# Kernel optimization log

Measured on AMD Instinct MI355X. Metric: run time of the kernel, lower is better.

Reference implementation:

```python
"""One inference step of a 1-layer hybrid streaming encoder (parallel head groups, Hymba-style).

Layer (post-norm, DeepNorm):
  h   = x @ w_in                       (one combined projection, columns split between groups)
  A   = gated DeltaNet group           (short causal conv on q/k/v, per-head decay, gated rmsnorm)
  B   = differential attention group   (two softmax maps per head, learned lambda, rotary, subln)
  x   = LN(alpha * x + concat(A, B) @ w_o)
  x   = LN(alpha * x + ConvGLU(x))     (up-proj -> causal depthwise conv (width 3) -> SiLU gate -> down)
All token mixing is chunk-causal with CHUNK = 64 (attention: block-causal chunk mask;
recurrence / convolutions: per-frame causal).

Inputs:
  x_prompt        (BATCH, SEQ, D_MODEL)       first SEQ frames of BATCH new streams, positions 0..SEQ-1
  x_sample        (DEC_BATCH, DEC_SEQ, D_MODEL) next frames of running streams, positions PAST_LEN..
  cache_k         (DEPTH, DEC_BATCH, PAST_LEN, DIFF_HEADS, 2*DIFF_DH)  rotated [k1|k2] rows
  cache_v         (DEPTH, DEC_BATCH, PAST_LEN, DIFF_HEADS, DIFF_DV)
  state_gdn       (DEPTH, DEC_BATCH, GDN_HEADS, GDN_DK, GDN_DV)        delta-rule matrix state
  state_conv_qkv  (DEPTH, DEC_BATCH, GDN_CONV-1, GDN_QKV)              last pre-conv q/k/v rows
  state_conv_ffn  (DEPTH, DEC_BATCH, FFN_CONV-1, 2*D_FF)               last up-projected rows
  then the weights (leading DEPTH axis).
Output tuple:
  (y_prompt        (BATCH, SEQ, D_MODEL),
   y_sample        (DEC_BATCH, DEC_SEQ, D_MODEL),
   k_prompt        (DEPTH, BATCH, SEQ, DIFF_HEADS, 2*DIFF_DH),
   v_prompt        (DEPTH, BATCH, SEQ, DIFF_HEADS, DIFF_DV),
   gdn_prompt      (DEPTH, BATCH, GDN_HEADS, GDN_DK, GDN_DV),
   conv_qkv_prompt (DEPTH, BATCH, GDN_CONV-1, GDN_QKV),
   conv_ffn_prompt (DEPTH, BATCH, FFN_CONV-1, 2*D_FF),
   k_sample        (DEPTH, DEC_BATCH, DEC_SEQ, DIFF_HEADS, 2*DIFF_DH),
   v_sample        (DEPTH, DEC_BATCH, DEC_SEQ, DIFF_HEADS, DIFF_DV),
   gdn_sample      (DEPTH, DEC_BATCH, GDN_HEADS, GDN_DK, GDN_DV),
   conv_qkv_sample (DEPTH, DEC_BATCH, GDN_CONV-1, GDN_QKV),
   conv_ffn_sample (DEPTH, DEC_BATCH, FFN_CONV-1, 2*D_FF))
"""
import math
import jax, jax.numpy as jnp
from jax import lax

D_MODEL = 1024
BATCH = 4
SEQ = 8192
DEPTH = 1
DEC_BATCH = 8
DEC_SEQ = 32
PAST_LEN = 4096

CHUNK = 64
GDN_HEADS = 4
GDN_DK = 128
GDN_DV = 128
GDN_CONV = 4
DIFF_HEADS = 4
DIFF_DH = 64
DIFF_DV = 2 * DIFF_DH
ROPE_THETA = 10000.0
Q_BLOCK = 128
D_FF = 2816
FFN_CONV = 3
LN_EPS = 1e-5
RMS_EPS = 1e-6
NEG_INF = -1e30

GDN_QK = GDN_HEADS * GDN_DK
GDN_V = GDN_HEADS * GDN_DV
GDN_QKV = 2 * GDN_QK + GDN_V
DIFF_QK = DIFF_HEADS * 2 * DIFF_DH
DIFF_V = DIFF_HEADS * DIFF_DV
D_IN = GDN_QKV + GDN_V + 2 * GDN_HEADS + 2 * DIFF_QK + DIFF_V
D_MIX = GDN_V + DIFF_V
DEEPNORM_ALPHA = (2 * DEPTH) ** 0.25
DEEPNORM_BETA = (8 * DEPTH) ** -0.25


def layer_norm(x, g, b):
    xf = x.astype(jnp.float32)
    mu = jnp.mean(xf, -1, keepdims=True)
    var = jnp.mean(jnp.square(xf - mu), -1, keepdims=True)
    return ((xf - mu) * lax.rsqrt(var + LN_EPS) * g + b).astype(x.dtype)


def rms_norm(x, w):
    xf = x.astype(jnp.float32)
    return (xf * lax.rsqrt(jnp.mean(xf * xf, -1, keepdims=True) + RMS_EPS) * w).astype(x.dtype)


def l2norm(x):
    xf = x.astype(jnp.float32)
    return (xf * lax.rsqrt(jnp.sum(xf * xf, -1, keepdims=True) + 1e-6)).astype(x.dtype)


def causal_dwconv(x, buf, w):
    width = w.shape[0]
    T = x.shape[1]
    xp = jnp.concatenate([buf.astype(x.dtype), x], axis=1)
    y = sum(xp[:, j:j + T] * w[j] for j in range(width))
    return y, xp[:, T:]


def rope(x, pos):
    half = DIFF_DH // 2
    inv = ROPE_THETA ** (-jnp.arange(half, dtype=jnp.float32) * (2.0 / DIFF_DH))
    ang = pos.astype(jnp.float32)[:, None] * inv[None, :]
    cos = jnp.cos(ang)[:, None, None, :]
    sin = jnp.sin(ang)[:, None, None, :]
    xf = x.astype(jnp.float32)
    x1, x2 = xf[..., :half], xf[..., half:]
    return jnp.concatenate([x1 * cos - x2 * sin, x2 * cos + x1 * sin], -1).astype(x.dtype)


def gdn_chunked(q, k, v, g, beta, s0, chunk):
    """Gated delta rule, exact per-token recurrence evaluated in chunks of `chunk` frames.
    S_t = exp(g_t) S_{t-1};  S_t += k_t beta_t (v_t - S_t^T k_t)^T;  o_t = S_t^T q_t / sqrt(dk)
    q,k [B,T,H,Dk] (l2-normalised), v [B,T,H,Dv], g/beta [B,T,H], s0 [B,H,Dk,Dv]."""
    f32 = jnp.float32
    B, T, H, Dk = q.shape
    Dv = v.shape[-1]
    N = T // chunk

    def split(t):
        t = t.astype(f32).reshape(B, N, chunk, H, *t.shape[3:])
        return jnp.moveaxis(t, (1, 3), (0, 2))

    qc = split(q) * (Dk ** -0.5)
    kc = split(k)
    vc = split(v)
    bc = split(beta)
    gc = jnp.cumsum(split(g), axis=-1)
    idx = jnp.arange(chunk)
    incl = idx[:, None] >= idx[None, :]
    decay = jnp.exp(jnp.where(incl, gc[..., :, None] - gc[..., None, :], -jnp.inf))
    kb = kc * bc[..., None]
    a_low = jnp.where(idx[:, None] > idx[None, :],
                      jnp.einsum('nbhid,nbhjd->nbhij', kb, kc) * decay, 0.0)
    eye = jnp.eye(chunk, dtype=f32)
    t_inv = lax.linalg.triangular_solve(eye + a_low, jnp.broadcast_to(eye, a_low.shape),
                                        left_side=True, lower=True, unit_diagonal=True)
    u = t_inv @ (vc * bc[..., None])
    w = t_inv @ (kb * jnp.exp(gc)[..., None])
    qk = jnp.einsum('nbhid,nbhjd->nbhij', qc, kc) * decay

    def step(S, xs):
        q_i, k_i, u_i, w_i, g_i, qk_i = xs
        v_new = u_i - w_i @ S
        o_i = (q_i * jnp.exp(g_i)[..., None]) @ S + qk_i @ v_new
        g_last = g_i[..., -1:]
        S = S * jnp.exp(g_last)[..., None] + jnp.einsum(
            'bhcd,bhce->bhde', k_i * jnp.exp(g_last - g_i)[..., None], v_new)
        return S, o_i

    S, o = lax.scan(step, s0.astype(f32), (qc, kc, u, w, gc, qk))
    o = jnp.moveaxis(o, (0, 2), (1, 3)).reshape(B, T, H, Dv)
    return o.astype(v.dtype), S.astype(s0.dtype)


def diff_attention(q, k, v, q_pos, k_pos, lam):
    """Differential attention with block-causal chunk mask, swept over query blocks.
    q [B,Tq,H,2,Dh], k [B,Tk,H,2,Dh], v [B,Tk,H,Dv] -> [B,Tq,H,Dv]"""
    B, Tq = q.shape[:2]
    nqb = max(Tq // Q_BLOCK, 1)
    bq = Tq // nqb
    qb = jnp.moveaxis(q.reshape(B, nqb, bq, *q.shape[2:]), 1, 0)
    pb = q_pos.reshape(nqb, bq)
    k_chunk = k_pos // CHUNK
    scale = DIFF_DH ** -0.5

    def block(args):
        qi, pi = args
        mask = k_chunk[None, :] <= (pi // CHUNK)[:, None]
        s = jnp.einsum('bqhmd,bkhmd->bhmqk', qi, k).astype(jnp.float32) * scale
        p = jax.nn.softmax(jnp.where(mask, s, NEG_INF), axis=-1)
        a = p[:, :, 0] - lam * p[:, :, 1]
        return jnp.einsum('bhqk,bkhd->bqhd', a.astype(v.dtype), v)

    o = lax.map(block, (qb, pb))
    return jnp.moveaxis(o, 0, 1).reshape(B, Tq, *o.shape[3:])


def trunk_layer(x, pos, k_past, v_past, s0, conv_qkv_buf, conv_ffn_buf, p, lam_init):
    f32 = jnp.float32
    B, T, _ = x.shape
    h = x @ p["w_in"]
    o1 = GDN_QKV
    o2 = o1 + GDN_V
    o3 = o2 + GDN_HEADS
    o4 = o3 + GDN_HEADS
    o5 = o4 + DIFF_QK
    o6 = o5 + DIFF_QK
    qkv_a, gate_a, a_a, b_a = h[..., :o1], h[..., o1:o2], h[..., o2:o3], h[..., o3:o4]
    q_b, k_b, v_b = h[..., o4:o5], h[..., o5:o6], h[..., o6:]

    qkv_c, new_conv_qkv = causal_dwconv(qkv_a, conv_qkv_buf, p["gdn_conv_w"])
    qkv_c = jax.nn.silu(qkv_c)
    qa = l2norm(qkv_c[..., :GDN_QK].reshape(B, T, GDN_HEADS, GDN_DK))
    ka = l2norm(qkv_c[..., GDN_QK:2 * GDN_QK].reshape(B, T, GDN_HEADS, GDN_DK))
    va = qkv_c[..., 2 * GDN_QK:].reshape(B, T, GDN_HEADS, GDN_DV)
    g = -jnp.exp(p["gdn_a_log"].astype(f32)) * jax.nn.softplus(
        a_a.astype(f32) + p["gdn_dt_bias"].astype(f32))
    beta = jax.nn.sigmoid(b_a.astype(f32))
    chunk = CHUNK if T % CHUNK == 0 else T
    oa, s_new = gdn_chunked(qa, ka, va, g, beta, s0, chunk)
    oa = rms_norm(oa, p["gdn_norm_w"]) * jax.nn.silu(gate_a.reshape(B, T, GDN_HEADS, GDN_DV))

    qd = rope(q_b.reshape(B, T, DIFF_HEADS, 2, DIFF_DH), pos)
    kd = rope(k_b.reshape(B, T, DIFF_HEADS, 2, DIFF_DH), pos)
    vd = v_b.reshape(B, T, DIFF_HEADS, DIFF_DV)
    new_k = kd.reshape(B, T, DIFF_HEADS, 2 * DIFF_DH)
    if k_past is None:
        k_all, v_all, k_pos = kd, vd, pos
    else:
        past = k_past.shape[1]
        k_all = jnp.concatenate(
            [k_past.reshape(B, past, DIFF_HEADS, 2, DIFF_DH).astype(kd.dtype), kd], axis=1)
        v_all = jnp.concatenate([v_past.astype(vd.dtype), vd], axis=1)
        k_pos = jnp.concatenate([jnp.arange(past, dtype=pos.dtype), pos])
    lv = p["diff_lambda"].astype(f32)
    lam = jnp.exp(jnp.sum(lv[0] * lv[1])) - jnp.exp(jnp.sum(lv[2] * lv[3])) + lam_init
    ob = diff_attention(qd, k_all, v_all, pos, k_pos, lam)
    ob = rms_norm(ob, p["diff_subln_w"]) * (1.0 - lam_init)

    mix = jnp.concatenate([oa.reshape(B, T, GDN_V), ob.reshape(B, T, DIFF_V).astype(oa.dtype)],
                          axis=-1) @ p["w_o"]
    x = layer_norm(DEEPNORM_ALPHA * x + mix, p["ln1_g"], p["ln1_b"])

    u, new_conv_ffn = causal_dwconv(x @ p["w_up"], conv_ffn_buf, p["ffn_conv_w"])
    u = u + p["ffn_conv_b"]
    y = (jax.nn.silu(u[..., :D_FF]) * u[..., D_FF:]) @ p["w_down"]
    x = layer_norm(DEEPNORM_ALPHA * x + y, p["ln2_g"], p["ln2_b"])
    return x, new_k, vd, s_new, new_conv_qkv, new_conv_ffn


def setup_inputs(seed: int = 0) -> dict:
    key = jax.random.key(seed)
    ks = jax.random.split(key, 26)
    f32 = jnp.float32

    def nrm(k, shape, s):
        return jax.random.normal(k, shape, f32) * s

    L = DEPTH
    dt = jnp.exp(jax.random.uniform(ks[10], (L, GDN_HEADS), f32, math.log(1e-3), math.log(1e-1)))
    return {
        "x_prompt": nrm(ks[0], (BATCH, SEQ, D_MODEL), 1.0),
        "x_sample": nrm(ks[1], (DEC_BATCH, DEC_SEQ, D_MODEL), 1.0),
        "cache_k": nrm(ks[2], (L, DEC_BATCH, PAST_LEN, DIFF_HEADS, 2 * DIFF_DH), 1.0),
        "cache_v": nrm(ks[3], (L, DEC_BATCH, PAST_LEN, DIFF_HEADS, DIFF_DV), 1.0),
        "state_gdn": nrm(ks[4], (L, DEC_BATCH, GDN_HEADS, GDN_DK, GDN_DV), 0.5),
        "state_conv_qkv": nrm(ks[5], (L, DEC_BATCH, GDN_CONV - 1, GDN_QKV), 1.0),
        "state_conv_ffn": nrm(ks[6], (L, DEC_BATCH, FFN_CONV - 1, 2 * D_FF), 1.0),
        "w_in": nrm(ks[7], (L, D_MODEL, D_IN), D_MODEL ** -0.5),
        "gdn_conv_w": nrm(ks[8], (L, GDN_CONV, GDN_QKV), GDN_CONV ** -0.5),
        "gdn_a_log": jnp.log(jax.random.uniform(ks[9], (L, GDN_HEADS), f32, 1.0, 16.0)),
        "gdn_dt_bias": dt + jnp.log(-jnp.expm1(-dt)),
        "gdn_norm_w": 1.0 + nrm(ks[11], (L, GDN_DV), 0.02),
        "diff_lambda": nrm(ks[12], (L, 4, DIFF_DH), 0.1),
        "diff_subln_w": 1.0 + nrm(ks[13], (L, DIFF_DV), 0.02),
        "w_o": nrm(ks[14], (L, D_MIX, D_MODEL), D_MIX ** -0.5 * DEEPNORM_BETA),
        "ln1_g": 1.0 + nrm(ks[15], (L, D_MODEL), 0.02),
        "ln1_b": nrm(ks[16], (L, D_MODEL), 0.02),
        "w_up": nrm(ks[17], (L, D_MODEL, 2 * D_FF), D_MODEL ** -0.5),
        "ffn_conv_w": nrm(ks[18], (L, FFN_CONV, 2 * D_FF), FFN_CONV ** -0.5),
        "ffn_conv_b": nrm(ks[19], (L, 2 * D_FF), 0.02),
        "w_down": nrm(ks[20], (L, D_FF, D_MODEL), D_FF ** -0.5 * DEEPNORM_BETA),
        "ln2_g": 1.0 + nrm(ks[21], (L, D_MODEL), 0.02),
        "ln2_b": nrm(ks[22], (L, D_MODEL), 0.02),
    }


def reference(x_prompt, x_sample, cache_k, cache_v, state_gdn, state_conv_qkv, state_conv_ffn,
              w_in, gdn_conv_w, gdn_a_log, gdn_dt_bias, gdn_norm_w, diff_lambda, diff_subln_w,
              w_o, ln1_g, ln1_b, w_up, ffn_conv_w, ffn_conv_b, w_down, ln2_g, ln2_b):
    Bp, Tp, _ = x_prompt.shape
    Ts = x_sample.shape[1]
    past = cache_k.shape[2]
    pos_p = jnp.arange(Tp, dtype=jnp.int32)
    pos_s = past + jnp.arange(Ts, dtype=jnp.int32)
    xp, xs = x_prompt, x_sample
    outs_p, outs_s = [], []
    for l in range(DEPTH):
        p = {"w_in": w_in[l], "gdn_conv_w": gdn_conv_w[l], "gdn_a_log": gdn_a_log[l],
             "gdn_dt_bias": gdn_dt_bias[l], "gdn_norm_w": gdn_norm_w[l],
             "diff_lambda": diff_lambda[l], "diff_subln_w": diff_subln_w[l], "w_o": w_o[l],
             "ln1_g": ln1_g[l], "ln1_b": ln1_b[l], "w_up": w_up[l], "ffn_conv_w": ffn_conv_w[l],
             "ffn_conv_b": ffn_conv_b[l], "w_down": w_down[l], "ln2_g": ln2_g[l], "ln2_b": ln2_b[l]}
        lam_init = 0.8 - 0.6 * math.exp(-0.3 * l)
        s0_p = jnp.zeros((Bp, GDN_HEADS, GDN_DK, GDN_DV), jnp.float32)
        cq0_p = jnp.zeros((Bp, GDN_CONV - 1, GDN_QKV), xp.dtype)
        cf0_p = jnp.zeros((Bp, FFN_CONV - 1, 2 * D_FF), xp.dtype)
        xp, kp, vp, sp, cqp, cfp = trunk_layer(xp, pos_p, None, None, s0_p, cq0_p, cf0_p, p, lam_init)
        xs, ksn, vsn, ssn, cqs, cfs = trunk_layer(xs, pos_s, cache_k[l], cache_v[l], state_gdn[l],
                                                  state_conv_qkv[l], state_conv_ffn[l], p, lam_init)
        outs_p.append((kp, vp, sp, cqp, cfp))
        outs_s.append((ksn, vsn, ssn, cqs, cfs))

    def stk(outs, i):
        return jnp.stack([o[i] for o in outs])

    return (xp, xs,
            stk(outs_p, 0), stk(outs_p, 1), stk(outs_p, 2), stk(outs_p, 3), stk(outs_p, 4),
            stk(outs_s, 0), stk(outs_s, 1), stk(outs_s, 2), stk(outs_s, 3), stk(outs_s, 4))
```

## Files before the change

### kernel.hip

```cpp
#include <hip/hip_runtime.h>
#include <hip/hip_cooperative_groups.h>
#include <cstdio>
namespace cg = cooperative_groups;
#ifndef GREP_WHICH
#define GREP_WHICH 0
#endif
#ifndef AREP
#define AREP 1
#endif
#ifndef SREP
#define SREP 1
#endif

typedef unsigned short bf16_t;
typedef short bf16x8 __attribute__((ext_vector_type(8)));
typedef short s16x4 __attribute__((ext_vector_type(4)));
typedef float f32x4 __attribute__((ext_vector_type(4)));
typedef float f32x16 __attribute__((ext_vector_type(16)));
typedef unsigned u32x4 __attribute__((ext_vector_type(4)));
typedef unsigned u32x2 __attribute__((ext_vector_type(2)));
#define DI __device__ __forceinline__

constexpr int D = 1024, TP = 8192, BP = 4, MP = BP * TP, BS = 8, TS = 32, MS = BS * TS, M = MP + MS, PAST = 4096;
constexpr int DIN = 3592, NH1 = 3584, DFF = 2816, NUP = 2 * DFF;
constexpr int TKS = 4160;
constexpr int NITEM = BP * 128 * 4 + BS * 4;
constexpr int ITEM_B = 90112;
constexpr int LDS_BYTES = 160 * 1024;
constexpr float ALPHA = 1.189207115002721f;
constexpr float LAM_INIT = 0.2f;

constexpr size_t O_Y = 0, O_KP = 33816576, O_VP = 50593792, O_GP = 67371008, O_CQP = 67633152, O_CFP = 67651584,
                 O_KS = 67696640, O_VS = 67827712, O_GS = 67958784, O_CQS = 68483072, O_CFS = 68519936, O_END = 68610048;

constexpr size_t al256(size_t x) { return (x + 255) & ~(size_t)255; }
constexpr size_t WS_CTL = 0;
constexpr size_t WS_ROPE = 4096;
constexpr size_t WS_AB = WS_ROPE + (size_t)8192 * 32 * 8;
constexpr size_t WS_DL = WS_AB + (size_t)M * 8 * 4;
constexpr size_t WS_WIN = al256(WS_DL + NITEM * 4);
constexpr size_t WS_WO = WS_WIN + (size_t)NH1 * D * 2;
constexpr size_t WS_WUP = WS_WO + (size_t)D * D * 2;
constexpr size_t WS_WDN = WS_WUP + (size_t)NUP * D * 2;
constexpr size_t WS_R1 = al256(WS_WDN + (size_t)D * DFF * 2);
constexpr size_t R1_SIZE = (size_t)NITEM * ITEM_B;
constexpr size_t WS_R2 = al256(WS_R1 + R1_SIZE);
constexpr size_t WS_R3 = al256(WS_R2 + (size_t)M * 1536 * 2);
constexpr size_t WS_R4 = WS_R3 + (size_t)M * 512 * 2;
constexpr size_t WS_R5 = al256(WS_R4 + (size_t)M * 512 * 2);
constexpr size_t KROWS = (size_t)MP + (size_t)BS * TKS;
constexpr size_t WS_R6 = al256(WS_R5 + KROWS * 512 * 2);
constexpr size_t VT_S_OFF = (size_t)BP * 4 * 128 * TP;
constexpr size_t WS_END = al256(WS_R6 + (VT_S_OFF + (size_t)BS * 4 * 128 * TKS) * 2);
constexpr size_t WS_CS1 = WS_END;
constexpr size_t WS_CS2 = WS_CS1 + (size_t)MS * NH1 * 4;
constexpr size_t WS_CS3 = WS_CS2 + (size_t)MS * D * 4;
constexpr size_t WS_CS4 = WS_CS3 + (size_t)MS * NUP * 4;
constexpr size_t WS_BAR = WS_CS4 + (size_t)MS * D * 4;
constexpr size_t WS_END2 = WS_BAR + 16384;
static_assert((size_t)M * DFF * 2 <= R1_SIZE, "GT must fit R1");
static_assert(WS_END2 <= (size_t)536870912, "workspace too large");

struct Params {
    const float *x_p, *x_s, *cache_k, *cache_v, *state_gdn, *state_cq, *state_cf;
    const float *w_in, *gdn_conv_w, *a_log, *dt_bias, *gdn_norm_w, *diff_lambda, *subln_w, *w_o, *ln1_g, *ln1_b, *w_up,
        *ffn_conv_w, *ffn_conv_b, *w_down, *ln2_g, *ln2_b;
    float* out; unsigned char* ws;
    int phase_lo, phase_hi;
};

extern __shared__ __attribute__((aligned(16))) unsigned char dyn_smem[];

typedef __bf16 bf16x2_t __attribute__((ext_vector_type(2)));
typedef float f32x2 __attribute__((ext_vector_type(2)));
DI unsigned pk2(float lo, float hi) { f32x2 v = {lo, hi}; bf16x2_t b = __builtin_convertvector(v, bf16x2_t); return __builtin_bit_cast(unsigned, b); }
DI bf16_t f2bf(float x) { return (bf16_t)(pk2(x, 0.f) & 0xffffu); }
DI float bf2f(bf16_t b) { return __uint_as_float(((unsigned)b) << 16); }
DI float bflo(unsigned u) { return __uint_as_float(u << 16); }
DI float bfhi(unsigned u) { return __uint_as_float(u & 0xffff0000u); }
DI float silu(float x) { return x / (1.f + __expf(-x)); }
DI int opaque_tid() { int t = threadIdx.x; asm volatile("" : "+v"(t)); return t; }
DI float wave_sum(float v) {
#pragma unroll
    for (int o = 1; o < 64; o <<= 1) v += __shfl_xor(v, o);
    return v;
}
DI const float* xrow_ptr(const Params& p, int row) { return row < MP ? p.x_p + (size_t)row * D : p.x_s + (size_t)(row - MP) * D; }

template <int MODE> DI int srccol(int n) {
    if (MODE == 1) {
        if (n < 2048) return n;
        return n + 8;
    }
    if (MODE == 2) { const int pn = n >> 8, j = n & 255; return j < 128 ? 128 * pn + j : DFF + 128 * pn + (j - 128); }
    return n;
}
struct TrItem { const float* W; bf16_t* WT; int K, N, k0, n0, mode; };
DI TrItem tr_decode(const Params& p, int it) {
    constexpr int I_IN = 16 * 56, I_O = 16 * 16, I_UP = 16 * 88;
    unsigned char* ws = p.ws; TrItem t; int r = it;
    if (r < I_IN) { t.W = p.w_in; t.WT = (bf16_t*)(ws + WS_WIN); t.K = D; t.N = DIN; t.k0 = (r / 56) * 64; t.n0 = (r % 56) * 64; t.mode = 1; return t; } r -= I_IN;
    if (r < I_O) { t.W = p.w_o; t.WT = (bf16_t*)(ws + WS_WO); t.K = D; t.N = D; t.k0 = (r / 16) * 64; t.n0 = (r % 16) * 64; t.mode = 0; return t; } r -= I_O;
    if (r < I_UP) { t.W = p.w_up; t.WT = (bf16_t*)(ws + WS_WUP); t.K = D; t.N = NUP; t.k0 = (r / 88) * 64; t.n0 = (r % 88) * 64; t.mode = 2; return t; } r -= I_UP;
    t.W = p.w_down; t.WT = (bf16_t*)(ws + WS_WDN); t.K = DFF; t.N = D; t.k0 = (r / 16) * 64; t.n0 = (r % 16) * 64; t.mode = 0; return t;
}
DI void tr_load(const TrItem& t, float (&v)[8]) {
    const int tid = threadIdx.x, n = t.n0 + (tid & 63);
    const int sc = t.mode == 1 ? (n < 2048 ? n : n + 8) : (t.mode == 2 ? srccol<2>(n) : n);
#pragma unroll
    for (int i = 0; i < 8; ++i) v[i] = t.W[(size_t)(t.k0 + (tid >> 6) + 8 * i) * t.N + sc];
}
DI void phase_prep(const Params& p) {
    const int tid = threadIdx.x, lane = tid & 63, wave = tid >> 6, nb = gridDim.x, bid = blockIdx.x;
    unsigned char* ws = p.ws;
    if (bid == 0 && tid < 64) {
        unsigned* ctl = (unsigned*)(ws + WS_CTL);
        float a = p.diff_lambda[lane] * p.diff_lambda[64 + lane], b = p.diff_lambda[128 + lane] * p.diff_lambda[192 + lane];
        a = wave_sum(a); b = wave_sum(b);
        if (lane == 0) { ctl[0] = 0u; ((float*)ctl)[1] = expf(a) - expf(b) + LAM_INIT; }
    }
    {
        constexpr int NT = 16 * 56 + 16 * 16 + 16 * 88 + 44 * 16;
        float* lds = (float*)dyn_smem;
        float v[8];
        TrItem cur = tr_decode(p, bid < NT ? bid : 0);
        if (bid < NT) tr_load(cur, v);
        for (int it = bid; it < NT; it += nb) {
            float nv[8]; TrItem nx = cur;
            if (it + nb < NT) { nx = tr_decode(p, it + nb); tr_load(nx, nv); }
#pragma unroll
            for (int i = 0; i < 8; ++i) lds[((tid >> 6) + 8 * i) * 65 + (tid & 63)] = v[i];
            __syncthreads();
#pragma unroll
            for (int i = 0; i < 8; ++i) { const int nn = (tid >> 6) + 8 * i, kk = tid & 63; cur.WT[(size_t)(cur.n0 + nn) * cur.K + cur.k0 + kk] = f2bf(lds[kk * 65 + nn]); }
            __syncthreads();
#pragma unroll
            for (int i = 0; i < 8; ++i) v[i] = nv[i];
            cur = nx;
        }
    }
    {
        float2* rope = (float2*)(ws + WS_ROPE);
        for (int idx = bid * 512 + tid; idx < 8192 * 32; idx += nb * 512) {
            const int pos = idx >> 5, d = idx & 31;
            const double inv = exp(-(double)d * (9.210340371976184 / 32.0));
            double a = (double)pos * inv;
            a -= 6.283185307179586 * rint(a * 0.15915494309189535);
            const float af = (float)a;
            rope[idx] = make_float2(__cosf(af), __sinf(af));
        }
    }
    {
        float* w8 = (float*)dyn_smem;
        __syncthreads();
        for (int i = tid; i < 1024 * 8; i += 512) w8[i] = p.w_in[(size_t)(i >> 3) * DIN + 2048 + (i & 7)];
        __syncthreads();
        bf16_t* XB = (bf16_t*)(ws + WS_R1);
        float* AB = (float*)(ws + WS_AB);
        f32x4 cv[4];
        {
            const int row = bid * 8 + wave;
            if (row < M) { const float* xr = xrow_ptr(p, row);
#pragma unroll
                for (int j = 0; j < 4; ++j) cv[j] = *(const f32x4*)(xr + lane * 4 + 256 * j); }
        }
        for (int row = bid * 8 + wave; row < M; row += nb * 8) {
            f32x4 nvx[4];
            if (row + nb * 8 < M) { const float* xn = xrow_ptr(p, row + nb * 8);
#pragma unroll
                for (int j = 0; j < 4; ++j) nvx[j] = *(const f32x4*)(xn + lane * 4 + 256 * j); }
            float acc[8];
#pragma unroll
            for (int c = 0; c < 8; ++c) acc[c] = 0.f;
#pragma unroll
            for (int j = 0; j < 4; ++j) {
                const int k0 = lane * 4 + 256 * j;
                const f32x4 v = cv[j];
                u32x2 o; o.x = pk2(v.x, v.y); o.y = pk2(v.z, v.w);
                *(u32x2*)(XB + (size_t)row * D + k0) = o;
#pragma unroll
                for (int e = 0; e < 4; ++e) {
                    const f32x4 wa = *(const f32x4*)(w8 + (k0 + e) * 8), wb = *(const f32x4*)(w8 + (k0 + e) * 8 + 4);
                    const float xv = v[e];
                    acc[0] += xv * wa.x; acc[1] += xv * wa.y; acc[2] += xv * wa.z; acc[3] += xv * wa.w;
                    acc[4] += xv * wb.x; acc[5] += xv * wb.y; acc[6] += xv * wb.z; acc[7] += xv * wb.w;
                }
            }
#pragma unroll
            for (int c = 0; c < 8; ++c) acc[c] = wave_sum(acc[c]);
            if (lane == 0) { *(f32x4*)(AB + (size_t)row * 8) = (f32x4){acc[0], acc[1], acc[2], acc[3]}; *(f32x4*)(AB + (size_t)row * 8 + 4) = (f32x4){acc[4], acc[5], acc[6], acc[7]}; }
#pragma unroll
            for (int j = 0; j < 4; ++j) cv[j] = nvx[j];
        }
        __syncthreads();
    }
    {
        bf16_t* KALL = (bf16_t*)(ws + WS_R5);
        const int nchunk = BS * TKS * 64;
        for (int c0 = bid * 512 + tid; c0 < nchunk; c0 += nb * 512 * 4) {
            f32x4 v0[4], v1[4]; int st[4]; size_t dsto[4];
#pragma unroll
            for (int u = 0; u < 4; ++u) {
                const int c = c0 + u * nb * 512;
                st[u] = 0;
                if (c < nchunk) {
                    const int col8 = c & 63, r = c >> 6, b = r / TKS, pp = r % TKS;
                    dsto[u] = ((size_t)MP + (size_t)b * TKS + pp) * 512 + col8 * 8;
                    if (pp < PAST) { const float* sp = p.cache_k + ((size_t)(b * PAST + pp) * 512 + col8 * 8); v0[u] = *(const f32x4*)sp; v1[u] = *(const f32x4*)(sp + 4); st[u] = 1; }
                    else if (pp >= PAST + TS) st[u] = 2;
                }
            }
#pragma unroll
            for (int u = 0; u < 4; ++u) {
                if (st[u] == 1) { u32x4 o; o.x = pk2(v0[u].x, v0[u].y); o.y = pk2(v0[u].z, v0[u].w); o.z = pk2(v1[u].x, v1[u].y); o.w = pk2(v1[u].z, v1[u].w); *(u32x4*)(KALL + dsto[u]) = o; }
                else if (st[u] == 2) *(u32x4*)(KALL + dsto[u]) = (u32x4){0u, 0u, 0u, 0u};
            }
        }
    }
    {
        bf16_t* VTS = (bf16_t*)(ws + WS_R6) + VT_S_OFF;
        bf16_t* t = (bf16_t*)dyn_smem;
        f32x4 cvv[4];
        auto ldv = [&](int it, f32x4 (&v)[4]) {
            const int blk = it % 65, bh = it / 65, b = bh >> 2, h = bh & 3;
            if (blk < 64) {
#pragma unroll
                for (int i = 0; i < 4; ++i) { const int id = tid + 512 * i, key = id >> 5, c4 = id & 31;
                    v[i] = *(const f32x4*)(p.cache_v + ((size_t)(b * PAST + blk * 64 + key) * 512 + h * 128 + c4 * 4)); }
            }
        };
        if (bid < BS * 4 * 65) ldv(bid, cvv);
        for (int it = bid; it < BS * 4 * 65; it += nb) {
            const int blk = it % 65, bh = it / 65;
            f32x4 nvv[4];
            if (it + nb < BS * 4 * 65) ldv(it + nb, nvv);
            if (blk < 64) {
                __syncthreads();
#pragma unroll
                for (int i = 0; i < 4; ++i) {
                    const int id = tid + 512 * i, key = id >> 5, c4 = id & 31;
                    const f32x4 v = cvv[i];
                    bf16_t* d = t + key * 130 + c4 * 4;
                    *(unsigned*)d = pk2(v.x, v.y); *(unsigned*)(d + 2) = pk2(v.z, v.w);
                }
                __syncthreads();
                const int dv = tid >> 2, part = tid & 3;
                unsigned o[8];
#pragma unroll
                for (int i = 0; i < 8; ++i) { const int k0 = part * 16 + 2 * i; o[i] = (unsigned)t[k0 * 130 + dv] | ((unsigned)t[(k0 + 1) * 130 + dv] << 16); }
                bf16_t* dst = VTS + ((size_t)(bh * 128 + dv) * TKS + blk * 64 + part * 16);
                *(u32x4*)dst = (u32x4){o[0], o[1], o[2], o[3]}; *(u32x4*)(dst + 8) = (u32x4){o[4], o[5], o[6], o[7]};
            } else {
                if (tid < 128) { bf16_t* dst = VTS + ((size_t)(bh * 128 + tid) * TKS + PAST + TS);
#pragma unroll
                    for (int i = 0; i < 4; ++i) *(u32x4*)(dst + 8 * i) = (u32x4){0u, 0u, 0u, 0u}; }
            }
#pragma unroll
            for (int i = 0; i < 4; ++i) cvv[i] = nvv[i];
        }
        __syncthreads();
    }
}

constexpr int BM = 256, BK = 64, HALF = 128, NXCD = 8, WGM = 8, HT = HALF * BK;
DI void stage_rc(int b, int& R, int& C) {
    const int st = b / 1024, sb = b % 1024, swz = sb ^ (((sb >> 9) & 1) << 5);
    R = (st >> 1) * 16 + swz / 64; C = (st & 1) * 32 + (swz % 64) / 2;
}
DI int lds_byte(int r, int c) {
    const int st = (r >> 4) * 2 + (c >> 5), rr = r & 15, cc = c & 31, ob = rr * 64 + cc * 2;
    return st * 1024 + (ob ^ (((ob >> 9) & 1) << 5));
}

#define SHM ((bf16_t*)dyn_smem)
#define SA(b, h) (SHM + ((b) * 2 + (h)) * HT)
#define SB(b, h) (SHM + (4 + (b) * 2 + (h)) * HT)
#define STAGE(P, BASE, br, kt) do { const bf16_t* _gb = (BASE) + ((long)(br) * K + (long)(kt) * BK); \
      __builtin_amdgcn_global_load_lds((const unsigned*)(_gb + so0), (unsigned*)((char*)(P) + threadIdx.x * 16), 16, 0, 0); \
      __builtin_amdgcn_global_load_lds((const unsigned*)(_gb + 64 * K + so0), (unsigned*)((char*)(P) + threadIdx.x * 16 + 8192), 16, 0, 0); } while (0)
#define LDA(dst, b, h) for (int m = 0; m < 4; ++m) for (int k = 0; k < 2; ++k) \
    dst[m][k] = *reinterpret_cast<const bf16x8*>((char*)SA(b, h) + lds_byte(wr * 64 + m * 16 + fr, k * 32 + fq * 8))
#define LDB(dst, b, h) for (int n = 0; n < 2; ++n) for (int k = 0; k < 2; ++k) \
    dst[n][k] = *reinterpret_cast<const bf16x8*>((char*)SB(b, h) + lds_byte(wc * 32 + n * 16 + fr, k * 32 + fq * 8))
#define MMA(ai, bj, At, Bt_) do { __builtin_amdgcn_s_setprio(1); \
    for (int m = 0; m < 4; ++m) for (int n = 0; n < 2; ++n) for (int k = 0; k < 2; ++k) \
      acc[ai][bj][m][n] = __builtin_amdgcn_mfma_f32_16x16x32_bf16(At[m][k], Bt_[n][k], acc[ai][bj][m][n], 0, 0, 0); \
    __builtin_amdgcn_s_setprio(0); } while (0)
#define WAIT_V(n) asm volatile("s_waitcnt vmcnt(" #n ")" ::: "memory")
#define WAIT_L(n) asm volatile("s_waitcnt lgkmcnt(" #n ")" ::: "memory")
#define BAR __builtin_amdgcn_s_barrier()
#define SCHED __builtin_amdgcn_sched_barrier(0)

template <int K> DI void gemm_tile(const bf16_t* __restrict__ A, const bf16_t* __restrict__ Bt, const int brow, const int bcol, f32x4 (&acc)[2][2][4][2]) {
    const int wid = threadIdx.x >> 6, lane = threadIdx.x & 63, wr = wid >> 2, wc = wid & 3, fr = lane & 15, fq = lane >> 4;
    unsigned so0;
    { int _r, _c; stage_rc(threadIdx.x * 16, _r, _c); so0 = (unsigned)(_r * K + _c); }
#pragma unroll
    for (int a = 0; a < 2; ++a)
#pragma unroll
        for (int b = 0; b < 2; ++b)
#pragma unroll
            for (int m = 0; m < 4; ++m)
#pragma unroll
                for (int n = 0; n < 2; ++n) acc[a][b][m][n] = (f32x4){0.f, 0.f, 0.f, 0.f};
    bf16x8 At[4][2], B0[2][2], B1[2][2];
    constexpr int nt = K / BK;
    STAGE(SB(0, 0), Bt, bcol, 0); STAGE(SA(0, 0), A, brow, 0);
    STAGE(SB(0, 1), Bt, bcol + HALF, 0); STAGE(SA(0, 1), A, brow + HALF, 0);
    if (wr == 1) BAR;
    WAIT_V(4); BAR;
    STAGE(SB(1, 0), Bt, bcol, 1); STAGE(SA(1, 0), A, brow, 1); STAGE(SB(1, 1), Bt, bcol + HALF, 1);
    WAIT_V(6); BAR;
    for (int t = 0; t < nt - 2; t += 2) {
        LDB(B0, 0, 0); SCHED; LDA(At, 0, 0); STAGE(SA(1, 1), A, brow + HALF, t + 1);
        WAIT_L(8); BAR; WAIT_L(0); MMA(0, 0, At, B0); BAR; SCHED;
        LDB(B1, 0, 1); STAGE(SB(0, 0), Bt, bcol, t + 2);
        BAR; WAIT_L(0); MMA(0, 1, At, B1); BAR;
        LDA(At, 0, 1); STAGE(SA(0, 0), A, brow, t + 2);
        BAR; WAIT_L(0); MMA(1, 0, At, B0); BAR; SCHED;
        STAGE(SB(0, 1), Bt, bcol + HALF, t + 2);
        WAIT_V(6); BAR; MMA(1, 1, At, B1); BAR;
        LDB(B0, 1, 0); SCHED; LDA(At, 1, 0); STAGE(SA(0, 1), A, brow + HALF, t + 2);
        WAIT_L(8); BAR; WAIT_L(0); MMA(0, 0, At, B0); BAR; SCHED;
        LDB(B1, 1, 1); STAGE(SB(1, 0), Bt, bcol, t + 3);
        BAR; WAIT_L(0); MMA(0, 1, At, B1); BAR;
        LDA(At, 1, 1); STAGE(SA(1, 0), A, brow, t + 3);
        BAR; WAIT_L(0); MMA(1, 0, At, B0); BAR; SCHED;
        STAGE(SB(1, 1), Bt, bcol + HALF, t + 3);
        WAIT_V(6); BAR; MMA(1, 1, At, B1); BAR;
    }
    { LDB(B0, 0, 0); LDA(At, 0, 0); STAGE(SA(1, 1), A, brow + HALF, nt - 1);
      BAR; WAIT_L(0); MMA(0, 0, At, B0); BAR;
      LDB(B1, 0, 1); BAR; WAIT_L(0); MMA(0, 1, At, B1); BAR;
      LDA(At, 0, 1); WAIT_V(4); BAR; WAIT_L(0); MMA(1, 0, At, B0); MMA(1, 1, At, B1); BAR; }
    { LDB(B0, 1, 0); LDA(At, 1, 0); WAIT_V(2); BAR; WAIT_L(0); MMA(0, 0, At, B0); BAR;
      LDB(B1, 1, 1); WAIT_V(0); BAR; WAIT_L(0); MMA(0, 1, At, B1); BAR;
      LDA(At, 1, 1); BAR; WAIT_L(0); MMA(1, 0, At, B0); MMA(1, 1, At, B1); BAR; }
    if (wr == 0) BAR;
}

DI void tile_of(int L, int nM, int nN, int& pm, int& pn) {
    const int nwg = nM * nN; int wgid = L;
    { const int q = nwg / NXCD, r = nwg % NXCD, xcd = wgid % NXCD, off = wgid / NXCD; wgid = (xcd < r ? xcd * (q + 1) : r * (q + 1) + (xcd - r) * q) + off; }
    const int nig = WGM * nN, gid = wgid / nig, fm = gid * WGM, gsz = min(nM - fm, WGM);
    pm = fm + ((wgid % nig) % gsz); pn = (wgid % nig) / gsz;
}

constexpr int CST = 260;
DI void stage_half(const f32x4 (&acc)[2][2][4][2], const int ai) {
    const int tid_ = opaque_tid(), wid = tid_ >> 6, lane = tid_ & 63, wr = wid >> 2, wc = wid & 3, fr = lane & 15, fq = lane >> 4;
    float* base = (float*)dyn_smem + (wr * 64 + fq * 4) * CST + wc * 32 + fr;
#pragma unroll
    for (int m = 0; m < 4; ++m)
#pragma unroll
        for (int j = 0; j < 4; ++j)
#pragma unroll
            for (int bj = 0; bj < 2; ++bj)
#pragma unroll
                for (int n = 0; n < 2; ++n) base[(m * 16 + j) * CST + bj * 128 + n * 16] = ai == 0 ? acc[0][bj][m][n][j] : acc[1][bj][m][n][j];
}
#define CT ((const float*)dyn_smem)

DI void epi_in_half(const Params& p, int pm, int pn, int ai) {
    unsigned char* ws = p.ws;
    const int tid = opaque_tid(), brow = pm * BM + ai * 128, bcol = pn * BM;
    const bool samp = pm == 128;
    if (pn < 8) {
        bf16_t* dst = pn < 6 ? (bf16_t*)(ws + WS_R2) : (bf16_t*)(ws + WS_R3);
        const int ld = pn < 6 ? 1536 : 512, c0 = pn < 6 ? bcol : bcol - 1536;
#pragma unroll 4
        for (int i = 0; i < 16; ++i) {
            const int id = tid + 512 * i, r = id >> 6, c4 = (id & 63) * 4, row = brow + r;
            const f32x4 v = *(const f32x4*)(CT + r * CST + c4);
            u32x2 o; o.x = pk2(v.x, v.y); o.y = pk2(v.z, v.w);
            *(u32x2*)(dst + (size_t)row * ld + c0 + c4) = o;
            if (pn < 6) {
                if (!samp) { const int t = row & (TP - 1); if (t >= TP - 3) *(f32x4*)(p.out + O_CQP + (size_t)((row >> 13) * 3 + t - (TP - 3)) * 1536 + c0 + c4) = v; }
                else { const int rr = row - MP, t = rr & 31; if (t >= TS - 3) *(f32x4*)(p.out + O_CQS + (size_t)((rr >> 5) * 3 + t - (TS - 3)) * 1536 + c0 + c4) = v; }
            }
        }
        return;
    }
    if (pn < 12) {
        const bool isq = pn < 10;
        const float* rope = (const float*)(ws + WS_ROPE);
        bf16_t* QB = (bf16_t*)(ws + WS_R4); bf16_t* KALL = (bf16_t*)(ws + WS_R5);
        const float qs = 0.125f * 1.4426950408889634f;
#pragma unroll 2
        for (int i = 0; i < 8; ++i) {
            const int id = tid + 512 * i, r = id >> 5, q = id & 31, hl = q >> 4, map = (q >> 3) & 1, d4 = (q & 7) * 4, row = brow + r;
            const int cl = hl * 128 + map * 64 + d4, col = ((pn & 1) * 2 + hl) * 128 + map * 64 + d4;
            const f32x4 x1 = *(const f32x4*)(CT + r * CST + cl), x2 = *(const f32x4*)(CT + r * CST + cl + 32);
            int pos; size_t krow; float* kout;
            if (!samp) { pos = row & (TP - 1); krow = row; kout = p.out + O_KP + (size_t)row * 512; }
            else { const int rr = row - MP; pos = PAST + (rr & 31); krow = (size_t)MP + (size_t)(rr >> 5) * TKS + pos; kout = p.out + O_KS + (size_t)rr * 512; }
            const f32x4 t0 = *(const f32x4*)(rope + (size_t)(pos * 32 + d4) * 2), t1 = *(const f32x4*)(rope + (size_t)(pos * 32 + d4) * 2 + 4);
            const f32x4 cs = (f32x4){t0.x, t0.z, t1.x, t1.z}, sn = (f32x4){t0.y, t0.w, t1.y, t1.w};
            const f32x4 y1 = x1 * cs - x2 * sn, y2 = x2 * cs + x1 * sn;
            if (isq) {
                u32x2 o1, o2; o1.x = pk2(y1.x * qs, y1.y * qs); o1.y = pk2(y1.z * qs, y1.w * qs); o2.x = pk2(y2.x * qs, y2.y * qs); o2.y = pk2(y2.z * qs, y2.w * qs);
                *(u32x2*)(QB + (size_t)row * 512 + col) = o1; *(u32x2*)(QB + (size_t)row * 512 + col + 32) = o2;
            } else {
                *(f32x4*)(kout + col) = y1; *(f32x4*)(kout + col + 32) = y2;
                u32x2 o1, o2; o1.x = pk2(y1.x, y1.y); o1.y = pk2(y1.z, y1.w); o2.x = pk2(y2.x, y2.y); o2.y = pk2(y2.z, y2.w);
                *(u32x2*)(KALL + krow * 512 + col) = o1; *(u32x2*)(KALL + krow * 512 + col + 32) = o2;
            }
        }
        return;
    }
    {
        bf16_t* VT = (bf16_t*)(ws + WS_R6);
#pragma unroll 4
        for (int i = 0; i < 16; ++i) {
            const int id = tid + 512 * i, r = id >> 6, c4 = (id & 63) * 4, row = brow + r, col = (pn & 1) * 256 + c4;
            const f32x4 v = *(const f32x4*)(CT + r * CST + c4);
            float* vout = samp ? p.out + O_VS + (size_t)(row - MP) * 512 + col : p.out + O_VP + (size_t)row * 512 + col;
            *(f32x4*)vout = v;
        }
#pragma unroll 1
        for (int i = 0; i < 2; ++i) {
            const int id = tid + 512 * i, rg = id >> 6, c4 = (id & 63) * 4, row0 = brow + rg * 8;
            f32x4 v[8];
#pragma unroll
            for (int e = 0; e < 8; ++e) v[e] = *(const f32x4*)(CT + (rg * 8 + e) * CST + c4);
#pragma unroll
            for (int e = 0; e < 4; ++e) {
                const int colg = (pn & 1) * 256 + c4 + e, head = colg >> 7, dv = colg & 127;
                u32x4 o; o.x = pk2(v[0][e], v[1][e]); o.y = pk2(v[2][e], v[3][e]); o.z = pk2(v[4][e], v[5][e]); o.w = pk2(v[6][e], v[7][e]);
                bf16_t* d;
                if (samp) { const int rr = row0 - MP; d = VT + VT_S_OFF + ((size_t)(((rr >> 5) * 4 + head) * 128 + dv) * TKS + PAST + (rr & 31)); }
                else d = VT + ((size_t)(((row0 >> 13) * 4 + head) * 128 + dv) * TP + (row0 & (TP - 1)));
                *(u32x4*)d = o;
            }
        }
    }
}

template <int WHICH> DI void epi_res_half(const Params& p, int pm, int pn, int ai) {
    const int tid = opaque_tid(), brow = pm * BM + ai * 128, bcol = pn * BM;
#pragma unroll 4
    for (int i = 0; i < 16; ++i) {
        const int id = tid + 512 * i, r = id >> 6, c4 = (id & 63) * 4, row = brow + r;
        const f32x4 v = *(const f32x4*)(CT + r * CST + c4);
        float* o = p.out + O_Y + (size_t)row * D + bcol + c4;
        const float* rs = WHICH == 0 ? xrow_ptr(p, row) + bcol + c4 : o;
        const f32x4 x = *(const f32x4*)rs;
        *(f32x4*)o = x * ALPHA + v;
    }
}

constexpr int UST = 264;
DI void epi_up(const Params& p, const f32x4 (&acc)[2][2][4][2], int pm, int pn) {
    unsigned char* ws = p.ws;
    bf16_t* U = (bf16_t*)dyn_smem;
    float* BND = (float*)(ws + WS_R5);
    const bool samp = pm == 128;
    const int brow = pm * BM, tid = opaque_tid();
    {
        const int wid = tid >> 6, lane = tid & 63, wr = wid >> 2, wc = wid & 3, fr = lane & 15, fq = lane >> 4;
        bf16_t* base = U + (wr * 64 + fq * 4) * UST + wc * 32 + fr;
#pragma unroll
        for (int ai = 0; ai < 2; ++ai)
#pragma unroll
            for (int m = 0; m < 4; ++m)
#pragma unroll
                for (int j = 0; j < 4; ++j)
#pragma unroll
                    for (int bj = 0; bj < 2; ++bj)
#pragma unroll
                        for (int n = 0; n < 2; ++n) base[(ai * 128 + m * 16 + j) * UST + bj * 128 + n * 16] = f2bf(acc[ai][bj][m][n][j]);
    }
    __syncthreads();
    {
        const int nb = samp ? 32 * 256 : 4 * 256;
        for (int id = tid; id < nb; id += 512) {
            const int cl = id & 255, q = id >> 8;
            const int oc = (cl >> 7) * DFF + 128 * pn + (cl & 127);
            int rr, bslot, u;
            if (!samp) { bslot = q; rr = q < 2 ? q : 252 + q; u = pm; }
            else { bslot = q & 3; rr = (q >> 2) * 32 + (bslot < 2 ? bslot : 28 + bslot); u = 128 + (q >> 2); }
            const float v = bf2f(U[rr * UST + cl]);
            BND[((size_t)u * 4 + bslot) * NUP + oc] = v;
            if (bslot >= 2) {
                if (samp) p.out[O_CFS + (size_t)((q >> 2) * 2 + bslot - 2) * NUP + oc] = v;
                else if ((pm & 31) == 31) p.out[O_CFP + (size_t)((pm >> 5) * 2 + bslot - 2) * NUP + oc] = v;
            }
        }
    }
    {
        const int c = tid & 127, rs = tid >> 7, cg_ = 128 * pn + c, cv_ = DFF + 128 * pn + c;
        const float wg0 = p.ffn_conv_w[cg_], wg1 = p.ffn_conv_w[NUP + cg_], wg2 = p.ffn_conv_w[2 * NUP + cg_], bg = p.ffn_conv_b[cg_];
        const float wv0 = p.ffn_conv_w[cv_], wv1 = p.ffn_conv_w[NUP + cv_], wv2 = p.ffn_conv_w[2 * NUP + cv_], bv = p.ffn_conv_b[cv_];
        bf16_t* GT = (bf16_t*)(ws + WS_R1);
        const int r0 = rs * 64;
        float g1 = 0.f, g2 = 0.f, v1 = 0.f, v2 = 0.f;
        if (r0 >= 2) { g1 = bf2f(U[(r0 - 2) * UST + c]); g2 = bf2f(U[(r0 - 1) * UST + c]); v1 = bf2f(U[(r0 - 2) * UST + 128 + c]); v2 = bf2f(U[(r0 - 1) * UST + 128 + c]); }
#pragma unroll 4
        for (int r = r0; r < r0 + 64; ++r) {
            const float g3 = bf2f(U[r * UST + c]), v3 = bf2f(U[r * UST + 128 + c]);
            const bool skip = samp ? ((r & 31) < 2) : (r < 2);
            if (!skip) {
                const float cg2 = wg0 * g1 + wg1 * g2 + wg2 * g3 + bg, cv2 = wv0 * v1 + wv1 * v2 + wv2 * v3 + bv;
                GT[(size_t)(brow + r) * DFF + 128 * pn + c] = f2bf(silu(cg2) * cv2);
            }
            g1 = g2; g2 = g3; v1 = v2; v2 = v3;
        }
    }
}

template <int K> DI void skinny_gemm(const bf16_t* __restrict__ A, const bf16_t* __restrict__ Bt, float* __restrict__ C, const int N) {
    const int tid = opaque_tid(), lane = tid & 63, w = __builtin_amdgcn_readfirstlane(tid >> 6), fr = lane & 15, fq = lane >> 4;
    float* red = (float*)dyn_smem;
    constexpr int KW = K / 8, NKS = KW / 32;
    const int ntile = 8 * (N / 32);
    for (int t = blockIdx.x; t < ntile; t += gridDim.x) {
        const int rm = t & 7, cn = t >> 3;
        const bf16_t* ap = A + (size_t)(32 * rm + fr) * K + w * KW + 8 * fq;
        const bf16_t* bp = Bt + (size_t)(32 * cn + fr) * K + w * KW + 8 * fq;
        f32x4 acc[2][2];
#pragma unroll
        for (int i = 0; i < 2; ++i)
#pragma unroll
            for (int j = 0; j < 2; ++j) acc[i][j] = (f32x4){0.f, 0.f, 0.f, 0.f};
#pragma unroll 4
        for (int ks = 0; ks < NKS; ++ks) {
            const bf16x8 a0 = *(const bf16x8*)(ap + ks * 32), a1 = *(const bf16x8*)(ap + (size_t)16 * K + ks * 32);
            const bf16x8 b0 = *(const bf16x8*)(bp + ks * 32), b1 = *(const bf16x8*)(bp + (size_t)16 * K + ks * 32);
            acc[0][0] = __builtin_amdgcn_mfma_f32_16x16x32_bf16(a0, b0, acc[0][0], 0, 0, 0);
            acc[0][1] = __builtin_amdgcn_mfma_f32_16x16x32_bf16(a0, b1, acc[0][1], 0, 0, 0);
            acc[1][0] = __builtin_amdgcn_mfma_f32_16x16x32_bf16(a1, b0, acc[1][0], 0, 0, 0);
            acc[1][1] = __builtin_amdgcn_mfma_f32_16x16x32_bf16(a1, b1, acc[1][1], 0, 0, 0);
        }
        __syncthreads();
#pragma unroll
        for (int i = 0; i < 2; ++i)
#pragma unroll
            for (int j = 0; j < 2; ++j)
#pragma unroll
                for (int e = 0; e < 4; ++e) red[(w * 32 + 16 * i + 4 * fq + e) * 33 + 16 * j + fr] = acc[i][j][e];
        __syncthreads();
#pragma unroll
        for (int o2 = 0; o2 < 2; ++o2) {
            const int o = tid + 512 * o2, r = o >> 5, c = o & 31;
            float sum = 0.f;
#pragma unroll
            for (int ww = 0; ww < 8; ++ww) sum += red[(ww * 32 + r) * 33 + c];
            C[(size_t)(32 * rm + r) * N + 32 * cn + c] = sum;
        }
    }
    __syncthreads();
}

template <int WHICH> DI void gemm_phase(const Params& p) {
    unsigned char* ws = p.ws;
    const bf16_t* A; const bf16_t* Bt; int N; constexpr int K = WHICH == 4 ? DFF : D; float* CS;
    if (WHICH == 1) { A = (const bf16_t*)(ws + WS_R1); Bt = (const bf16_t*)(ws + WS_WIN); N = NH1; CS = (float*)(ws + WS_CS1); }
    else if (WHICH == 2) { A = (const bf16_t*)(ws + WS_R2); Bt = (const bf16_t*)(ws + WS_WO); N = D; CS = (float*)(ws + WS_CS2); }
    else if (WHICH == 3) { A = (const bf16_t*)(ws + WS_R3); Bt = (const bf16_t*)(ws + WS_WUP); N = NUP; CS = (float*)(ws + WS_CS3); }
    else { A = (const bf16_t*)(ws + WS_R1); Bt = (const bf16_t*)(ws + WS_WDN); N = D; CS = (float*)(ws + WS_CS4); }
    skinny_gemm<K>(A + (size_t)MP * K, Bt, CS, N);
    const int nM = MP / BM, nN = N / BM, ntile = nM * nN;
    for (int L0 = blockIdx.x; L0 < ntile * (WHICH == GREP_WHICH ? 2 : 1); L0 += gridDim.x) {
        const int L = L0 % ntile;
        int pm, pn; tile_of(L, nM, nN, pm, pn);
        f32x4 acc[2][2][4][2];
        gemm_tile<K>(A, Bt, pm * BM, pn * BM, acc);
        if (WHICH == 3) epi_up(p, acc, pm, pn);
        else {
#pragma unroll
            for (int ai = 0; ai < 2; ++ai) {
                stage_half(acc, ai);
                __syncthreads();
                if (WHICH == 1) epi_in_half(p, pm, pn, ai);
                else if (WHICH == 2) epi_res_half<0>(p, pm, pn, ai);
                else epi_res_half<1>(p, pm, pn, ai);
                __syncthreads();
            }
        }
        __syncthreads();
    }
}

template <int WHICH> DI void ln_phase(const Params& p) {
    const int lane = threadIdx.x & 63, wave = threadIdx.x >> 6;
    const float* g = WHICH == 0 ? p.ln1_g : p.ln2_g; const float* b = WHICH == 0 ? p.ln1_b : p.ln2_b;
    bf16_t* X1B = (bf16_t*)(p.ws + WS_R3);
    f32x4 gv[4], bv[4];
#pragma unroll
    for (int j = 0; j < 4; ++j) { gv[j] = *(const f32x4*)(g + lane * 4 + 256 * j); bv[j] = *(const f32x4*)(b + lane * 4 + 256 * j); }
    for (int row = blockIdx.x * 8 + wave; row < M; row += gridDim.x * 8) {
        float* xr = p.out + O_Y + (size_t)row * D;
        f32x4 v[4]; float s = 0.f;
        if (row < MP) {
#pragma unroll
            for (int j = 0; j < 4; ++j) v[j] = *(const f32x4*)(xr + lane * 4 + 256 * j);
        } else {
            const float* rs = WHICH == 0 ? p.x_s + (size_t)(row - MP) * D : xr;
            const float* cs = (const float*)(p.ws + (WHICH == 0 ? WS_CS2 : WS_CS4)) + (size_t)(row - MP) * D;
#pragma unroll
            for (int j = 0; j < 4; ++j) v[j] = *(const f32x4*)(rs + lane * 4 + 256 * j) * ALPHA + *(const f32x4*)(cs + lane * 4 + 256 * j);
        }
#pragma unroll
        for (int j = 0; j < 4; ++j) s += (v[j].x + v[j].y) + (v[j].z + v[j].w);
        const float mean = wave_sum(s) * (1.f / D); float s2 = 0.f;
#pragma unroll
        for (int j = 0; j < 4; ++j) { v[j] = v[j] - mean; s2 += (v[j].x * v[j].x + v[j].y * v[j].y) + (v[j].z * v[j].z + v[j].w * v[j].w); }
        const float rstd = rsqrtf(wave_sum(s2) * (1.f / D) + 1e-5f);
#pragma unroll
        for (int j = 0; j < 4; ++j) {
            const f32x4 o = v[j] * rstd * gv[j] + bv[j];
            *(f32x4*)(xr + lane * 4 + 256 * j) = o;
            if (WHICH == 0) { u32x2 q; q.x = pk2(o.x, o.y); q.y = pk2(o.z, o.w); *(u32x2*)(X1B + (size_t)row * D + lane * 4 + 256 * j) = q; }
        }
    }
}

DI void fixup_phase(const Params& p) {
    const float* BND = (const float*)(p.ws + WS_R5);
    bf16_t* GT = (bf16_t*)(p.ws + WS_R1);
    {
        const float* CS3 = (const float*)(p.ws + WS_CS3);
        for (int idx = blockIdx.x * 512 + threadIdx.x; idx < MS * DFF; idx += gridDim.x * 512) {
            const int c = idx % DFF, r = idx / DFF, b = r >> 5, t = r & 31, ng = (c >> 7) * 256 + (c & 127), nv = ng + 128;
            float g[3], v[3];
#pragma unroll
            for (int k = 0; k < 3; ++k) {
                const int tt = t - 2 + k;
                if (tt >= 0) { g[k] = CS3[(size_t)(b * 32 + tt) * NUP + ng]; v[k] = CS3[(size_t)(b * 32 + tt) * NUP + nv]; }
                else { g[k] = p.state_cf[(size_t)(b * 2 + 2 + tt) * NUP + c]; v[k] = p.state_cf[(size_t)(b * 2 + 2 + tt) * NUP + DFF + c]; }
            }
            const float cg2 = p.ffn_conv_w[c] * g[0] + p.ffn_conv_w[NUP + c] * g[1] + p.ffn_conv_w[2 * NUP + c] * g[2] + p.ffn_conv_b[c];
            const float cv2 = p.ffn_conv_w[DFF + c] * v[0] + p.ffn_conv_w[NUP + DFF + c] * v[1] + p.ffn_conv_w[2 * NUP + DFF + c] * v[2] + p.ffn_conv_b[DFF + c];
            GT[((size_t)MP + r) * DFF + c] = f2bf(silu(cg2) * cv2);
            if (t >= 30) { p.out[O_CFS + (size_t)(b * 2 + t - 30) * NUP + c] = g[2]; p.out[O_CFS + (size_t)(b * 2 + t - 30) * NUP + DFF + c] = v[2]; }
        }
    }
    const int total = 128 * 2 * DFF;
    for (int idx = blockIdx.x * 512 + threadIdx.x; idx < total; idx += gridDim.x * 512) {
        const int c = idx % DFF, q = idx / DFF, r = q & 1, u = q >> 1;
        const float* cur = BND + (size_t)u * 4 * NUP;
        float pg[2], pv[2];
        if (u < 128) {
            if ((u & 31) == 0) { pg[0] = pg[1] = pv[0] = pv[1] = 0.f; }
            else { const float* pr = BND + (size_t)(u - 1) * 4 * NUP; pg[0] = pr[2 * NUP + c]; pg[1] = pr[3 * NUP + c]; pv[0] = pr[2 * NUP + DFF + c]; pv[1] = pr[3 * NUP + DFF + c]; }
        } else { const float* st = p.state_cf + (size_t)(u - 128) * 2 * NUP; pg[0] = st[c]; pg[1] = st[NUP + c]; pv[0] = st[DFF + c]; pv[1] = st[NUP + DFF + c]; }
        const float cg0 = cur[c], cg1 = cur[NUP + c], cv0 = cur[DFF + c], cv1 = cur[NUP + DFF + c];
        const float wg0 = p.ffn_conv_w[c], wg1 = p.ffn_conv_w[NUP + c], wg2 = p.ffn_conv_w[2 * NUP + c], bg = p.ffn_conv_b[c];
        const float wv0 = p.ffn_conv_w[DFF + c], wv1 = p.ffn_conv_w[NUP + DFF + c], wv2 = p.ffn_conv_w[2 * NUP + DFF + c], bv = p.ffn_conv_b[DFF + c];
        float g, v;
        if (r == 0) { g = wg0 * pg[0] + wg1 * pg[1] + wg2 * cg0 + bg; v = wv0 * pv[0] + wv1 * pv[1] + wv2 * cv0 + bv; }
        else { g = wg0 * pg[1] + wg1 * cg0 + wg2 * cg1 + bg; v = wv0 * pv[1] + wv1 * cv0 + wv2 * cv1 + bv; }
        const size_t row = u < 128 ? (size_t)u * 256 + r : (size_t)MP + (size_t)(u - 128) * 32 + r;
        GT[row * DFF + c] = f2bf(silu(g) * v);
    }
}

#define MFMA16(a, b, c) __builtin_amdgcn_mfma_f32_16x16x32_bf16((a), (b), (c), 0, 0, 0)
#define MFMA32(a, b, c) __builtin_amdgcn_mfma_f32_32x32x16_bf16((a), (b), (c), 0, 0, 0)
DI bf16x8 pack8(const f32x4 a, const f32x4 b) { u32x4 o; o.x = pk2(a.x, a.y); o.y = pk2(a.z, a.w); o.z = pk2(b.x, b.y); o.w = pk2(b.z, b.w); return __builtin_bit_cast(bf16x8, o); }
constexpr float GSCALE = 0.08838834764831845f;
constexpr int QST = 132, AST = 68, NST = 136, QKST = 72;
constexpr int L_QKV = 0, L_AM = 3 * 64 * QST * 4, L_KN = L_AM + 64 * AST * 4, L_QN = L_KN + 64 * NST * 2, L_GC = L_QN + 64 * NST * 2;
constexpr int L_QKS = 0, L_WS = 64 * QKST * 2;
static_assert(L_GC + 1024 <= LDS_BYTES, "gdn prep LDS");

DI void gdn_prep_phase(const Params& p) {
    unsigned char* ws = p.ws;
    float* QKVf = (float*)(dyn_smem + L_QKV); float* AM = (float*)(dyn_smem + L_AM);
    bf16_t* KN = (bf16_t*)(dyn_smem + L_KN); bf16_t* QN = (bf16_t*)(dyn_smem + L_QN);
    float* GC = (float*)(dyn_smem + L_GC); float* BETA = GC + 64; float* EG = GC + 128; float* ED = GC + 192;
    bf16_t* QKS = (bf16_t*)(dyn_smem + L_QKS); bf16_t* WSI = (bf16_t*)(dyn_smem + L_WS);
    const bf16_t* HQKV = (const bf16_t*)(ws + WS_R2);
    const float* AB = (const float*)(ws + WS_AB);
    float* DL = (float*)(ws + WS_DL);
    for (int r = blockIdx.x; r < MS; r += gridDim.x) {
        const int tid = opaque_tid(), b = r >> 5, t = r & 31, pos = PAST + t;
        const float* cs = (const float*)(ws + WS_CS1) + (size_t)r * NH1;
        if (t >= TS - 3) { for (int c = tid; c < 1536; c += 512) p.out[O_CQS + (size_t)(b * 3 + t - (TS - 3)) * 1536 + c] = cs[c]; }
        {
            const int which = tid >> 8, pr = tid & 255, hd = pr >> 6, mp = (pr >> 5) & 1, d = pr & 31, col = hd * 128 + mp * 64 + d;
            const float2 csn = ((const float2*)(ws + WS_ROPE))[pos * 32 + d];
            const float x1 = cs[2048 + which * 512 + col], x2 = cs[2048 + which * 512 + col + 32];
            const float y1 = x1 * csn.x - x2 * csn.y, y2 = x2 * csn.x + x1 * csn.y;
            if (which == 0) { const float qs = 0.125f * 1.4426950408889634f; bf16_t* QB = (bf16_t*)(ws + WS_R4) + ((size_t)MP + r) * 512; QB[col] = f2bf(y1 * qs); QB[col + 32] = f2bf(y2 * qs); }
            else { float* ko = p.out + O_KS + (size_t)r * 512; ko[col] = y1; ko[col + 32] = y2;
                   bf16_t* kk = (bf16_t*)(ws + WS_R5) + ((size_t)MP + (size_t)b * TKS + pos) * 512; kk[col] = f2bf(y1); kk[col + 32] = f2bf(y2); }
        }
        {
            const float vv = cs[3072 + tid];
            p.out[O_VS + (size_t)r * 512 + tid] = vv;
            ((bf16_t*)(ws + WS_R6))[VT_S_OFF + ((size_t)((b * 4 + (tid >> 7)) * 128 + (tid & 127)) * TKS + pos)] = f2bf(vv);
        }
    }
    for (int item = blockIdx.x; item < NITEM; item += gridDim.x) {
        const int tid = opaque_tid(), lane = tid & 63, wave = __builtin_amdgcn_readfirstlane(tid >> 6), fr = lane & 15, fq = lane >> 4;
        int h, b, c, row0, valid; bool samp;
        if (item < 2048) { h = item & 3; c = (item >> 2) & 127; b = item >> 9; row0 = b * TP + c * 64; valid = 64; samp = false; }
        else { const int j = item - 2048; h = j & 3; b = j >> 2; c = 0; row0 = MP + b * TS; valid = TS; samp = true; }
        unsigned char* ip = ws + WS_R1 + (size_t)item * ITEM_B;
        __syncthreads();
        {
            bf16_t* RAW = (bf16_t*)(dyn_smem + L_AM);
#pragma unroll
            for (int i = 0; i < 7; ++i) {
                const int id = tid + 512 * i;
                if (id < 67 * 48) {
                    const int rw = id / 48, ch = id % 48, part = ch >> 4, c8 = (ch & 15) * 8, gcol = part * 512 + h * 128 + c8, t = rw - 3;
                    u32x4 v = (u32x4){0u, 0u, 0u, 0u};
                    if (t >= 0) {
                        if (t < valid) {
                            if (!samp) v = *(const u32x4*)(HQKV + (size_t)(row0 + t) * 1536 + gcol);
                            else { const float* sp = (const float*)(ws + WS_CS1) + (size_t)(row0 - MP + t) * NH1 + gcol; const f32x4 f0 = *(const f32x4*)sp, f1 = *(const f32x4*)(sp + 4);
                                   v.x = pk2(f0.x, f0.y); v.y = pk2(f0.z, f0.w); v.z = pk2(f1.x, f1.y); v.w = pk2(f1.z, f1.w); }
                        }
                    }
                    else if (samp) { const float* sp = p.state_cq + (size_t)(b * 3 + 3 + t) * 1536 + gcol; const f32x4 f0 = *(const f32x4*)sp, f1 = *(const f32x4*)(sp + 4);
                                     v.x = pk2(f0.x, f0.y); v.y = pk2(f0.z, f0.w); v.z = pk2(f1.x, f1.y); v.w = pk2(f1.z, f1.w); }
                    else if (c != 0) v = *(const u32x4*)(HQKV + (size_t)(row0 + t) * 1536 + gcol);
                    *(u32x4*)(RAW + rw * 384 + ch * 8) = v;
                }
            }
            __syncthreads();
#pragma unroll 1
            for (int task = tid; task < 1536; task += 512) {
                const int col = task % 384, seg = task / 384, part = col >> 7, cc = col & 127, gcol = part * 512 + h * 128 + cc, t0 = seg * 16;
                const float w0 = p.gdn_conv_w[gcol], w1 = p.gdn_conv_w[1536 + gcol], w2 = p.gdn_conv_w[2 * 1536 + gcol], w3 = p.gdn_conv_w[3 * 1536 + gcol];
                float x0 = bf2f(RAW[(t0) * 384 + col]), x1 = bf2f(RAW[(t0 + 1) * 384 + col]), x2 = bf2f(RAW[(t0 + 2) * 384 + col]);
#pragma unroll
                for (int t = t0; t < t0 + 16; ++t) {
                    const float xv = bf2f(RAW[(t + 3) * 384 + col]);
                    const float y = w0 * x0 + w1 * x1 + w2 * x2 + w3 * xv;
                    QKVf[(part * 64 + t) * QST + cc] = t < valid ? silu(y) : 0.f;
                    x0 = x1; x1 = x2; x2 = xv;
                }
            }
        }
        if (tid < 64) {
            float g = 0.f, be = 0.f;
            if (tid < valid) {
                const float a = AB[(size_t)(row0 + tid) * 8 + h] + p.dt_bias[h], bb = AB[(size_t)(row0 + tid) * 8 + 4 + h];
                const float sp = a > 20.f ? a : log1pf(expf(a));
                g = -expf(p.a_log[h]) * sp; be = 1.f / (1.f + expf(-bb));
            }
            float gc = g;
#pragma unroll
            for (int o = 1; o < 64; o <<= 1) { const float n = __shfl_up(gc, o); if (lane >= o) gc += n; }
            const float gl = __shfl(gc, 63);
            GC[tid] = gc; BETA[tid] = be; EG[tid] = expf(gc); ED[tid] = expf(gl - gc);
            if (tid == 0) DL[item] = expf(gl);
        }
        __syncthreads();
        {
            const int row = tid >> 3, pt = tid & 7;
            float q[16], k[16]; float sq = 0.f, sk = 0.f;
#pragma unroll
            for (int e4 = 0; e4 < 4; ++e4) {
                const f32x4 a = *(const f32x4*)(QKVf + row * QST + 16 * pt + 4 * e4), bq = *(const f32x4*)(QKVf + (64 + row) * QST + 16 * pt + 4 * e4);
#pragma unroll
                for (int e = 0; e < 4; ++e) { q[4 * e4 + e] = a[e]; k[4 * e4 + e] = bq[e]; sq += a[e] * a[e]; sk += bq[e] * bq[e]; }
            }
#pragma unroll
            for (int o = 1; o < 8; o <<= 1) { sq += __shfl_xor(sq, o); sk += __shfl_xor(sk, o); }
            const float rq = rsqrtf(sq + 1e-6f), rk = rsqrtf(sk + 1e-6f), qg = rq * GSCALE * EG[row];
            u32x4 o0, o1;
            o0.x = pk2(q[0] * rq, q[1] * rq); o0.y = pk2(q[2] * rq, q[3] * rq); o0.z = pk2(q[4] * rq, q[5] * rq); o0.w = pk2(q[6] * rq, q[7] * rq);
            o1.x = pk2(q[8] * rq, q[9] * rq); o1.y = pk2(q[10] * rq, q[11] * rq); o1.z = pk2(q[12] * rq, q[13] * rq); o1.w = pk2(q[14] * rq, q[15] * rq);
            *(u32x4*)(QN + row * NST + 16 * pt) = o0; *(u32x4*)(QN + row * NST + 16 * pt + 8) = o1;
            o0.x = pk2(k[0] * rk, k[1] * rk); o0.y = pk2(k[2] * rk, k[3] * rk); o0.z = pk2(k[4] * rk, k[5] * rk); o0.w = pk2(k[6] * rk, k[7] * rk);
            o1.x = pk2(k[8] * rk, k[9] * rk); o1.y = pk2(k[10] * rk, k[11] * rk); o1.z = pk2(k[12] * rk, k[13] * rk); o1.w = pk2(k[14] * rk, k[15] * rk);
            *(u32x4*)(KN + row * NST + 16 * pt) = o0; *(u32x4*)(KN + row * NST + 16 * pt + 8) = o1;
#pragma unroll
            for (int e4 = 0; e4 < 4; ++e4) *(f32x4*)(QKVf + (64 + row) * QST + 16 * pt + 4 * e4) = (f32x4){k[4 * e4] * rk, k[4 * e4 + 1] * rk, k[4 * e4 + 2] * rk, k[4 * e4 + 3] * rk};
            bf16_t* QGf = (bf16_t*)(ip + 16384);
            const int rt = row >> 4, frr = row & 15, ks = pt >> 1;
#pragma unroll
            for (int f = 0; f < 4; ++f) {
                u32x2 o; o.x = pk2(q[4 * f] * qg, q[4 * f + 1] * qg); o.y = pk2(q[4 * f + 2] * qg, q[4 * f + 3] * qg);
                *(u32x2*)(QGf + (size_t)(((rt * 4 + ks) * 64 + f * 16 + frr) * 8 + 4 * (pt & 1))) = o;
            }
        }
        __syncthreads();
        {
            const bool isq = wave >= 4; const int ti = wave & 3;
            const bf16_t* As = isq ? QN : KN;
#pragma unroll
            for (int tj = 0; tj < 4; ++tj) {
                f32x4 acc = (f32x4){0.f, 0.f, 0.f, 0.f};
#pragma unroll
                for (int ks = 0; ks < 4; ++ks) {
                    const bf16x8 a = *(const bf16x8*)(As + (16 * ti + fr) * NST + 32 * ks + 8 * fq), bb = *(const bf16x8*)(KN + (16 * tj + fr) * NST + 32 * ks + 8 * fq);
                    acc = MFMA16(a, bb, acc);
                }
                const int jj = 16 * tj + fr; const float gj = GC[jj];
#pragma unroll
                for (int j = 0; j < 4; ++j) {
                    const int i = 16 * ti + 4 * fq + j;
                    const float dec = i >= jj ? expf(GC[i] - gj) : 0.f;
                    if (!isq) AM[i * AST + jj] = i > jj ? BETA[i] * acc[j] * dec : 0.f;
                    else QKS[i * QKST + jj] = f2bf(GSCALE * acc[j] * dec);
                }
            }
            bf16_t* KDTf = (bf16_t*)(ip + 32768);
#pragma unroll
            for (int i2 = 0; i2 < 2; ++i2) {
                const int f = tid + 512 * i2, ln = f & 63, ks2 = (f >> 6) & 1, dt = f >> 7, fq_ = ln >> 4, dk = 16 * dt + (ln & 15);
                float v[8];
#pragma unroll
                for (int e = 0; e < 8; ++e) { const int i = 32 * ks2 + 16 * (e >> 2) + 4 * fq_ + (e & 3); v[e] = bf2f(KN[i * NST + dk]) * ED[i]; }
                u32x4 o; o.x = pk2(v[0], v[1]); o.y = pk2(v[2], v[3]); o.z = pk2(v[4], v[5]); o.w = pk2(v[6], v[7]);
                *(u32x4*)(KDTf + (size_t)f * 8) = o;
            }
        }
        __syncthreads();
        {
            float* TM = (float*)(dyn_smem + L_QN);
            float* TMP = (float*)(dyn_smem + L_KN);
#pragma unroll
            for (int i = 0; i < 9; ++i) { const int id = tid + 512 * i; if (id < 64 * AST) TM[id] = 0.f; }
            __syncthreads();
            if (tid < 64) {
                const int d = tid >> 4, c = tid & 15;
                float y[16];
#pragma unroll
                for (int r = 0; r < 16; ++r) {
                    float sacc = r == c ? 1.f : 0.f;
                    const float* ar = AM + (16 * d + r) * AST + 16 * d;
#pragma unroll
                    for (int j = 0; j < r; ++j) sacc -= ar[j] * y[j];
                    y[r] = sacc;
                    TM[(16 * d + r) * AST + 16 * d + c] = sacc;
                }
            }
            __syncthreads();
            {
                const int blk = tid >> 8, r = (tid >> 4) & 15, c = tid & 15, rb = blk ? 3 : 1, cb = rb - 1;
                float t = 0.f;
#pragma unroll
                for (int j = 0; j < 16; ++j) t += AM[(16 * rb + r) * AST + 16 * cb + j] * TM[(16 * cb + j) * AST + 16 * cb + c];
                TMP[blk * 272 + r * 17 + c] = t;
                __syncthreads();
                float o = 0.f;
#pragma unroll
                for (int k = 0; k < 16; ++k) o -= TM[(16 * rb + r) * AST + 16 * rb + k] * TMP[blk * 272 + k * 17 + c];
                __syncthreads();
                TM[(16 * rb + r) * AST + 16 * cb + c] = o;
            }
            __syncthreads();
            {
                float t[2];
#pragma unroll
                for (int i2 = 0; i2 < 2; ++i2) {
                    const int o = tid + 512 * i2, r = o >> 5, c = o & 31;
                    float acc = 0.f;
#pragma unroll
                    for (int j = 0; j < 32; ++j) acc += AM[(32 + r) * AST + j] * TM[j * AST + c];
                    t[i2] = acc;
                }
#pragma unroll
                for (int i2 = 0; i2 < 2; ++i2) { const int o = tid + 512 * i2; TMP[(o >> 5) * 33 + (o & 31)] = t[i2]; }
                __syncthreads();
#pragma unroll
                for (int i2 = 0; i2 < 2; ++i2) {
                    const int o = tid + 512 * i2, r = o >> 5, c = o & 31;
                    float acc = 0.f;
#pragma unroll
                    for (int k = 0; k < 32; ++k) acc -= TM[(32 + r) * AST + 32 + k] * TMP[k * 33 + c];
                    t[i2] = acc;
                }
#pragma unroll
                for (int i2 = 0; i2 < 2; ++i2) { const int o = tid + 512 * i2; TM[(32 + (o >> 5)) * AST + (o & 31)] = t[i2]; }
            }
            __syncthreads();
            {
                bf16x8 Ah[4][2], Al[4][2];
#pragma unroll
                for (int rt = 0; rt < 4; ++rt)
#pragma unroll
                    for (int ks = 0; ks < 2; ++ks) {
                        const f32x4 a0 = *(const f32x4*)(TM + (16 * rt + fr) * AST + 32 * ks + 8 * fq), a1 = *(const f32x4*)(TM + (16 * rt + fr) * AST + 32 * ks + 8 * fq + 4);
                        u32x4 hq; hq.x = pk2(a0.x, a0.y); hq.y = pk2(a0.z, a0.w); hq.z = pk2(a1.x, a1.y); hq.w = pk2(a1.z, a1.w);
                        u32x4 lq; lq.x = pk2(a0.x - bflo(hq.x), a0.y - bfhi(hq.x)); lq.y = pk2(a0.z - bflo(hq.y), a0.w - bfhi(hq.y));
                        lq.z = pk2(a1.x - bflo(hq.z), a1.y - bfhi(hq.z)); lq.w = pk2(a1.z - bflo(hq.w), a1.w - bfhi(hq.w));
                        Ah[rt][ks] = __builtin_bit_cast(bf16x8, hq); Al[rt][ks] = __builtin_bit_cast(bf16x8, lq);
                    }
                const bool isw = wave >= 4;
                f32x4 xacc[2][4];
#pragma unroll
                for (int q = 0; q < 2; ++q)
#pragma unroll
                    for (int rt = 0; rt < 4; ++rt) xacc[q][rt] = (f32x4){0.f, 0.f, 0.f, 0.f};
#pragma unroll
                for (int ks = 0; ks < 2; ++ks) {
                    float sc8[8];
                    {
                        const f32x4 b0 = *(const f32x4*)(BETA + 32 * ks + 8 * fq), b1 = *(const f32x4*)(BETA + 32 * ks + 8 * fq + 4);
                        const f32x4 e0 = *(const f32x4*)(EG + 32 * ks + 8 * fq), e1 = *(const f32x4*)(EG + 32 * ks + 8 * fq + 4);
#pragma unroll
                        for (int e = 0; e < 4; ++e) { sc8[e] = isw ? b0[e] * e0[e] : b0[e]; sc8[4 + e] = isw ? b1[e] * e1[e] : b1[e]; }
                    }
#pragma unroll
                    for (int q = 0; q < 2; ++q) {
                        const int cc = ((2 * wave + q) & 7) * 16 + fr;
                        const float* src = QKVf + ((isw ? 64 : 128) + 32 * ks + 8 * fq) * QST + cc;
                        float v[8];
#pragma unroll
                        for (int e = 0; e < 8; ++e) v[e] = src[e * QST] * sc8[e];
                        u32x4 hq; hq.x = pk2(v[0], v[1]); hq.y = pk2(v[2], v[3]); hq.z = pk2(v[4], v[5]); hq.w = pk2(v[6], v[7]);
                        u32x4 lq; lq.x = pk2(v[0] - bflo(hq.x), v[1] - bfhi(hq.x)); lq.y = pk2(v[2] - bflo(hq.y), v[3] - bfhi(hq.y));
                        lq.z = pk2(v[4] - bflo(hq.z), v[5] - bfhi(hq.z)); lq.w = pk2(v[6] - bflo(hq.w), v[7] - bfhi(hq.w));
                        const bf16x8 Bh = __builtin_bit_cast(bf16x8, hq), Bl = __builtin_bit_cast(bf16x8, lq);
#pragma unroll
                        for (int rt = 0; rt < 4; ++rt) {
                            xacc[q][rt] = MFMA16(Ah[rt][ks], Bh, xacc[q][rt]);
                            xacc[q][rt] = MFMA16(Al[rt][ks], Bh, xacc[q][rt]);
                            xacc[q][rt] = MFMA16(Ah[rt][ks], Bl, xacc[q][rt]);
                        }
                    }
                }
                if (!isw) {
                    float* Uc = (float*)(ip + 57344);
#pragma unroll
                    for (int q = 0; q < 2; ++q)
#pragma unroll
                        for (int rt = 0; rt < 4; ++rt) *(f32x4*)(Uc + (size_t)((((2 * wave + q) * 4 + rt) * 64 + lane) * 4)) = xacc[q][rt];
                } else {
#pragma unroll
                    for (int q = 0; q < 2; ++q)
#pragma unroll
                        for (int rt = 0; rt < 4; ++rt)
#pragma unroll
                            for (int j = 0; j < 4; ++j) WSI[(16 * rt + 4 * fq + j) * NST + ((2 * wave + q) & 7) * 16 + fr] = f2bf(xacc[q][rt][j]);
                }
            }
        }
        __syncthreads();
        {
            bf16_t* Wf = (bf16_t*)ip; bf16_t* QKf = (bf16_t*)(ip + 49152);
#pragma unroll
            for (int i2 = 0; i2 < 2; ++i2) {
                const int f = tid + 512 * i2, ln = f & 63, ks = (f >> 6) & 3, rt = f >> 8, i = 16 * rt + (ln & 15), fq_ = ln >> 4;
                const u32x2 lo = *(const u32x2*)(WSI + i * NST + 32 * ks + 4 * fq_), hi = *(const u32x2*)(WSI + i * NST + 32 * ks + 16 + 4 * fq_);
                *(u32x4*)(Wf + (size_t)f * 8) = (u32x4){lo.x, lo.y, hi.x, hi.y};
            }
            {
                const int f = tid, ln = f & 63, ks2 = (f >> 6) & 1, rt = f >> 7, i = 16 * rt + (ln & 15), fq_ = ln >> 4;
                const u32x2 lo = *(const u32x2*)(QKS + i * QKST + 32 * ks2 + 4 * fq_), hi = *(const u32x2*)(QKS + i * QKST + 32 * ks2 + 16 + 4 * fq_);
                *(u32x4*)(QKf + (size_t)f * 8) = (u32x4){lo.x, lo.y, hi.x, hi.y};
            }
        }
    }
}

constexpr int OPB_B = 57344, L_OBUF = 2 * OPB_B, OST = 132;
static_assert(L_OBUF + 64 * OST * 4 <= LDS_BYTES, "scan LDS");
DI void gdn_scan(const Params& p, const bool samp, const int b, const int h) {
    unsigned char* ws = p.ws;
    const int tid = threadIdx.x, lane = tid & 63, w = __builtin_amdgcn_readfirstlane(tid >> 6), fr = lane & 15, fq = lane >> 4;
    const int nsteps = samp ? 1 : 128, valid = samp ? TS : 64;
    float* OBUF = (float*)(dyn_smem + L_OBUF);
    const bf16_t* HG = (const bf16_t*)(ws + WS_R3);
    bf16_t* OMIX = (bf16_t*)(ws + WS_R2);
    const float* DL = (const float*)(ws + WS_DL);
    f32x4 S[8];
#pragma unroll
    for (int dt = 0; dt < 8; ++dt) {
        if (samp) {
#pragma unroll
            for (int j = 0; j < 4; ++j) S[dt][j] = p.state_gdn[((size_t)(b * 4 + h) * 128 + 16 * dt + 4 * fq + j) * 128 + 16 * w + fr];
        } else S[dt] = (f32x4){0.f, 0.f, 0.f, 0.f};
    }
    const int item0 = samp ? 2048 + b * 4 + h : b * 512 + h;
    __syncthreads();
    {
        const unsigned char* ip = ws + WS_R1 + (size_t)item0 * ITEM_B;
#pragma unroll
        for (int i = 0; i < 7; ++i) *(u32x4*)(dyn_smem + (tid + 512 * i) * 16) = *(const u32x4*)(ip + (tid + 512 * i) * 16);
    }
    __syncthreads();
    const int erow = tid >> 3, ept = tid & 7;
    float nw[16];
#pragma unroll
    for (int e = 0; e < 16; ++e) nw[e] = p.gdn_norm_w[16 * ept + e];
    f32x4 U[4]; float dl; u32x4 g0, g1;
    auto side_load = [&](int c, f32x4 (&Uo)[4], float& dlo, u32x4& go0, u32x4& go1) {
        const int item = item0 + 4 * c;
        const float* Uc = (const float*)(ws + WS_R1 + (size_t)item * ITEM_B + 57344);
#pragma unroll
        for (int rt = 0; rt < 4; ++rt) Uo[rt] = *(const f32x4*)(Uc + ((w * 4 + rt) * 64 + lane) * 4);
        dlo = DL[item];
        const size_t grow = (samp ? (size_t)MP + b * TS : (size_t)b * TP + (size_t)c * 64) + erow;
        if (!samp) { go0 = *(const u32x4*)(HG + grow * 512 + h * 128 + 16 * ept); go1 = *(const u32x4*)(HG + grow * 512 + h * 128 + 16 * ept + 8); }
        else if (erow < TS) { const float* gp = (const float*)(ws + WS_CS1) + (grow - MP) * NH1 + 1536 + h * 128 + 16 * ept;
               const f32x4 f0 = *(const f32x4*)gp, f1 = *(const f32x4*)(gp + 4), f2 = *(const f32x4*)(gp + 8), f3 = *(const f32x4*)(gp + 12);
               go0 = (u32x4){pk2(f0.x, f0.y), pk2(f0.z, f0.w), pk2(f1.x, f1.y), pk2(f1.z, f1.w)}; go1 = (u32x4){pk2(f2.x, f2.y), pk2(f2.z, f2.w), pk2(f3.x, f3.y), pk2(f3.z, f3.w)}; }
        else { go0 = (u32x4){0u, 0u, 0u, 0u}; go1 = go0; }
    };
    side_load(0, U, dl, g0, g1);
#pragma unroll 1
    for (int c = 0; c < nsteps; ++c) {
        const int item = item0 + 4 * c;
        const unsigned char* ip = ws + WS_R1 + (size_t)item * ITEM_B;
        const bool nxt = c + 1 < nsteps;
        u32x4 pf[7];
        f32x4 Un[4]; float dln = 0.f; u32x4 gn0 = g0, gn1 = g1;
        if (nxt) {
#pragma unroll
            for (int i = 0; i < 7; ++i) pf[i] = *(const u32x4*)(ip + 4 * (size_t)ITEM_B + (tid + 512 * i) * 16);
            side_load(c + 1, Un, dln, gn0, gn1);
        }
        const unsigned char* buf = dyn_smem + (c & 1) * OPB_B;
        bf16x8 Sb[4];
#pragma unroll
        for (int ks = 0; ks < 4; ++ks) Sb[ks] = pack8(S[2 * ks], S[2 * ks + 1]);
        f32x4 vn[4];
#pragma unroll
        for (int rt = 0; rt < 4; ++rt) {
            f32x4 acc = (f32x4){0.f, 0.f, 0.f, 0.f};
#pragma unroll
            for (int ks = 0; ks < 4; ++ks) acc = MFMA16(*(const bf16x8*)(buf + ((rt * 4 + ks) * 64 + lane) * 16), Sb[ks], acc);
            vn[rt] = U[rt] - acc;
        }
        bf16x8 Vb[2];
        Vb[0] = pack8(vn[0], vn[1]); Vb[1] = pack8(vn[2], vn[3]);
#pragma unroll
        for (int rt = 0; rt < 4; ++rt) {
            f32x4 acc = (f32x4){0.f, 0.f, 0.f, 0.f};
#pragma unroll
            for (int ks = 0; ks < 4; ++ks) acc = MFMA16(*(const bf16x8*)(buf + 16384 + ((rt * 4 + ks) * 64 + lane) * 16), Sb[ks], acc);
#pragma unroll
            for (int ks2 = 0; ks2 < 2; ++ks2) acc = MFMA16(*(const bf16x8*)(buf + 49152 + ((rt * 2 + ks2) * 64 + lane) * 16), Vb[ks2], acc);
#pragma unroll
            for (int j = 0; j < 4; ++j) OBUF[(16 * rt + 4 * fq + j) * OST + 16 * w + fr] = acc[j];
        }
#pragma unroll
        for (int dt = 0; dt < 8; ++dt) {
            f32x4 acc = S[dt] * dl;
#pragma unroll
            for (int ks2 = 0; ks2 < 2; ++ks2) acc = MFMA16(*(const bf16x8*)(buf + 32768 + ((dt * 2 + ks2) * 64 + lane) * 16), Vb[ks2], acc);
            S[dt] = acc;
        }
        if (nxt) {
#pragma unroll
            for (int i = 0; i < 7; ++i) *(u32x4*)(dyn_smem + ((c + 1) & 1) * OPB_B + (tid + 512 * i) * 16) = pf[i];
        }
        __syncthreads();
        {
            float o[16]; float ss = 0.f;
#pragma unroll
            for (int e4 = 0; e4 < 4; ++e4) { const f32x4 a = *(const f32x4*)(OBUF + erow * OST + 16 * ept + 4 * e4);
#pragma unroll
                for (int e = 0; e < 4; ++e) { o[4 * e4 + e] = a[e]; ss += a[e] * a[e]; } }
#pragma unroll
            for (int of = 1; of < 8; of <<= 1) ss += __shfl_xor(ss, of);
            if (erow < valid) {
                const float r = rsqrtf(ss * (1.f / 128.f) + 1e-6f);
                const size_t grow = (samp ? (size_t)MP + b * TS : (size_t)b * TP + (size_t)c * 64) + erow;
                const unsigned gw[8] = {g0.x, g0.y, g0.z, g0.w, g1.x, g1.y, g1.z, g1.w};
                unsigned ow[8];
#pragma unroll
                for (int e = 0; e < 8; ++e) {
                    const float ga = bflo(gw[e]), gb = bfhi(gw[e]);
                    ow[e] = pk2(o[2 * e] * r * nw[2 * e] * silu(ga), o[2 * e + 1] * r * nw[2 * e + 1] * silu(gb));
                }
                *(u32x4*)(OMIX + grow * 1024 + h * 128 + 16 * ept) = (u32x4){ow[0], ow[1], ow[2], ow[3]};
                *(u32x4*)(OMIX + grow * 1024 + h * 128 + 16 * ept + 8) = (u32x4){ow[4], ow[5], ow[6], ow[7]};
            }
        }
        __syncthreads();
#pragma unroll
        for (int rt = 0; rt < 4; ++rt) U[rt] = Un[rt];
        dl = dln; g0 = gn0; g1 = gn1;
    }
    float* So = p.out + (samp ? O_GS : O_GP) + (size_t)(b * 4 + h) * 128 * 128;
#pragma unroll
    for (int dt = 0; dt < 8; ++dt)
#pragma unroll
        for (int j = 0; j < 4; ++j) So[(size_t)(16 * dt + 4 * fq + j) * 128 + 16 * w + fr] = S[dt][j];
}

constexpr int L_KT = 0, L_VT = 2 * 16384, L_ALX = L_VT + 2 * 16384, L_IDX = L_ALX + 8 * 2 * 32 * 4, L_QF = L_IDX + 256;
static_assert(L_QF + 8 * 8 * 1024 <= LDS_BYTES, "attn LDS");
DI int crow32(int i, int hh) { return (i & 3) + 8 * (i >> 2) + 4 * hh; }

DI void attn_item(const Params& p, const int idx, const float* lamp) {
    unsigned char* ws = p.ws;
    const int tid = opaque_tid(), lane = tid & 63, w = __builtin_amdgcn_readfirstlane(tid >> 6), r = lane & 31, hh = lane >> 5;
    bool samp; int b, h, qb = 0, ntiles, lastw; size_t qbase, kbase; const bf16_t* vtb; int vstride; bool active;
    if (idx < 32) { samp = true; b = idx >> 2; h = idx & 3; qbase = (size_t)MP + b * TS; kbase = (size_t)MP + (size_t)b * TKS; ntiles = 65; lastw = 64; active = w == 0;
                    vtb = (const bf16_t*)(ws + WS_R6) + VT_S_OFF + (size_t)((b * 4 + h) * 128) * TKS; vstride = TKS; }
    else { const int j = idx - 32; samp = false; qb = 31 - (j >> 4); b = (j & 15) >> 2; h = j & 3; qbase = (size_t)b * TP + qb * 256; kbase = (size_t)b * TP; ntiles = 4 * qb + 4; lastw = 4 * qb + (w >> 1); active = true;
           vtb = (const bf16_t*)(ws + WS_R6) + (size_t)((b * 4 + h) * 128) * TP; vstride = TP; }
    const bf16_t* KALL = (const bf16_t*)(ws + WS_R5) + kbase * 512 + h * 128;
    float* ALX = (float*)(dyn_smem + L_ALX) + w * 64;
    bf16_t* QF = (bf16_t*)(dyn_smem + L_QF) + w * 8 * 64 * 8;
    {
        const bf16_t* qp = (const bf16_t*)(ws + WS_R4) + (qbase + 32 * w + r) * 512 + h * 128 + 8 * hh;
        if (active) {
#pragma unroll
            for (int f = 0; f < 8; ++f) *(u32x4*)(QF + (f * 64 + lane) * 8) = *(const u32x4*)(qp + (f >> 2) * 64 + 16 * (f & 3));
        }
    }
    f32x16 O1[4], O2[4];
#pragma unroll
    for (int t = 0; t < 4; ++t)
#pragma unroll
        for (int i = 0; i < 16; ++i) { O1[t][i] = 0.f; O2[t][i] = 0.f; }
    float m1 = -1e30f, m2 = -1e30f, l1 = 0.f, l2 = 0.f;
    auto stage_tile = [&](int kt_, int buf_) {
        int ln = lane; asm volatile("" : "+v"(ln));
        const int krow_ = ln >> 4, vrow_ = ln >> 3;
        const unsigned kx = (ln & 15) ^ krow_, vx = (ln & 7) ^ (vrow_ >> 1);
        const unsigned klane = krow_ * 512, vlane = vrow_ * vstride;
#pragma unroll
        for (int j = 0; j < 2; ++j) {
            const int i = 2 * w + j;
            const bf16_t* kbase = KALL + ((size_t)kt_ * 64 + (((4 * i) & ~12) | (((4 * i) & 4) << 1) | (((4 * i) & 8) >> 1))) * 512;
            const bf16_t* vbase = vtb + (size_t)(8 * i) * vstride + (size_t)kt_ * 64;
            const unsigned ko = klane + ((kx ^ ((4 * i) & 15)) * 8), vo = vlane + ((vx ^ ((4 * i) & 7)) * 8);
            __builtin_amdgcn_global_load_lds((const unsigned*)(kbase + ko), (unsigned*)(dyn_smem + L_KT + buf_ * 16384 + i * 1024 + ln * 16), 16, 0, 0);
            __builtin_amdgcn_global_load_lds((const unsigned*)(vbase + vo), (unsigned*)(dyn_smem + L_VT + buf_ * 16384 + i * 1024 + ln * 16), 16, 0, 0);
        }
    };
    const int ky = hh ^ (r & 15), vzh = ((r >> 1) & 7) ^ hh;
    __syncthreads();
    stage_tile(0, 0);
    asm volatile("s_waitcnt vmcnt(0)" ::: "memory");
    __syncthreads();
    if (active) {
#pragma unroll
        for (int mp = 0; mp < 2; ++mp) {
            float mx = -1e30f;
#pragma unroll
            for (int sub = 0; sub < 2; ++sub) {
                f32x16 sc;
#pragma unroll
                for (int i = 0; i < 16; ++i) sc[i] = 0.f;
#pragma unroll
                for (int s = 0; s < 4; ++s) {
                    const bf16x8 ka = *(const bf16x8*)(dyn_smem + L_KT + (sub * 32 + r) * 256 + (((mp * 8 + 2 * s) ^ ky) * 16));
                    const bf16x8 qf = *(const bf16x8*)(QF + ((mp * 4 + s) * 64 + lane) * 8);
                    sc = MFMA32(ka, qf, sc);
                }
#pragma unroll
                for (int i = 0; i < 16; ++i) mx = fmaxf(mx, sc[i]);
            }
            const auto sw = __builtin_amdgcn_permlane32_swap(__float_as_uint(mx), __float_as_uint(mx), false, false);
            mx = fmaxf(__uint_as_float(sw[0]), __uint_as_float(sw[1]));
            if (mp == 0) m1 = mx; else m2 = mx;
        }
    }
#pragma unroll 1
    for (int kt = 0; kt < ntiles; ++kt) {
        const bool nxt = kt + 1 < ntiles;
        if (nxt) stage_tile(kt + 1, (kt + 1) & 1);
        if (active && kt <= lastw) {
            const unsigned char* Kb = dyn_smem + L_KT + (kt & 1) * 16384 + r * 256; const unsigned char* Vb = dyn_smem + L_VT + (kt & 1) * 16384 + r * 128;
            const float msk1 = (samp && kt == 64) ? 1e30f : 0.f;
            f32x16 scA, scB; bf16x8 PA[2], PB[2];
            float tm1 = -1e30f, tm2 = -1e30f;
#define ATT_QK(SUB, MP, SC) do { \
                _Pragma("unroll") for (int s_ = 0; s_ < 4; ++s_) { \
                    const bf16x8 ka_ = *(const bf16x8*)(Kb + (SUB) * 32 * 256 + ((((MP) * 8 + 2 * s_) ^ ky) * 16)); \
                    const bf16x8 qf_ = *(const bf16x8*)(QF + (((MP) * 4 + s_) * 64 + lane) * 8); \
                    SC = MFMA32(ka_, qf_, s_ == 0 ? zero16 : SC); } } while (0)
#define ATT_SM(SC, P, MM, LL, TM, MSK) do { \
                float ps_ = 0.f, tq_ = TM; const float mr_ = MM + MSK; \
                _Pragma("unroll") for (int i_ = 0; i_ < 16; ++i_) { tq_ = fmaxf(tq_, SC[i_]); SC[i_] = __builtin_amdgcn_exp2f(SC[i_] - mr_); ps_ += SC[i_]; } \
                TM = MSK != 0.f ? TM : tq_; \
                LL += ps_; \
                _Pragma("unroll") for (int sp_ = 0; sp_ < 2; ++sp_) { \
                    u32x4 a_; a_.x = pk2(SC[8 * sp_], SC[8 * sp_ + 1]); a_.y = pk2(SC[8 * sp_ + 2], SC[8 * sp_ + 3]); a_.z = pk2(SC[8 * sp_ + 4], SC[8 * sp_ + 5]); a_.w = pk2(SC[8 * sp_ + 6], SC[8 * sp_ + 7]); \
                    P[sp_] = __builtin_bit_cast(bf16x8, a_); } } while (0)
#define ATT_PV2(SUB, P1, P2) do { \
                _Pragma("unroll") for (int sp_ = 0; sp_ < 2; ++sp_) \
                    _Pragma("unroll") for (int t_ = 0; t_ < 4; ++t_) { \
                        const bf16x8 vb_ = *(const bf16x8*)(Vb + t_ * 32 * 128 + (((4 * (SUB) + 2 * sp_) ^ vzh) * 16)); \
                        O1[t_] = MFMA32(P1[sp_], vb_, O1[t_]); O2[t_] = MFMA32(P2[sp_], vb_, O2[t_]); } } while (0)
            f32x16 zero16;
#pragma unroll
            for (int i = 0; i < 16; ++i) zero16[i] = 0.f;
#pragma unroll 1
            for (int sub = 0; sub < 2; ++sub) {
                const float msk = sub ? msk1 : 0.f;
                ATT_QK(sub, 0, scA);
                __builtin_amdgcn_sched_barrier(0);
                ATT_QK(sub, 1, scB);
                ATT_SM(scA, PA, m1, l1, tm1, msk);
                __builtin_amdgcn_sched_barrier(0);
                ATT_SM(scB, PB, m2, l2, tm2, msk);
                __builtin_amdgcn_sched_barrier(0);
                ATT_PV2(sub, PA, PB);
                __builtin_amdgcn_sched_barrier(0);
            }
            {
                const auto s1_ = __builtin_amdgcn_permlane32_swap(__float_as_uint(tm1), __float_as_uint(tm1), false, false); tm1 = fmaxf(__uint_as_float(s1_[0]), __uint_as_float(s1_[1]));
                const auto s2_ = __builtin_amdgcn_permlane32_swap(__float_as_uint(tm2), __float_as_uint(tm2), false, false); tm2 = fmaxf(__uint_as_float(s2_[0]), __uint_as_float(s2_[1]));
                const float n1 = tm1 > m1 + 8.f ? tm1 : m1, n2 = tm2 > m2 + 8.f ? tm2 : m2;
                if (__any((n1 != m1) || (n2 != m2))) {
                    const float al1 = __builtin_amdgcn_exp2f(m1 - n1), al2 = __builtin_amdgcn_exp2f(m2 - n2);
                    l1 *= al1; l2 *= al2; m1 = n1; m2 = n2;
                    if (hh == 0) { ALX[r] = al1; ALX[32 + r] = al2; }
                    asm volatile("s_waitcnt lgkmcnt(0)" ::: "memory");
#pragma unroll
                    for (int g = 0; g < 4; ++g) {
                        const f32x4 a1 = *(const f32x4*)(ALX + 8 * g + 4 * hh), a2 = *(const f32x4*)(ALX + 32 + 8 * g + 4 * hh);
#pragma unroll
                        for (int t = 0; t < 4; ++t)
#pragma unroll
                            for (int j = 0; j < 4; ++j) { O1[t][4 * g + j] *= a1[j]; O2[t][4 * g + j] *= a2[j]; }
                    }
                    asm volatile("s_waitcnt lgkmcnt(0)" ::: "memory");
                }
            }
        }
        asm volatile("s_waitcnt vmcnt(0)" ::: "memory");
        __syncthreads();
    }
    if (active) {
        { const auto s1_ = __builtin_amdgcn_permlane32_swap(__float_as_uint(l1), __float_as_uint(l1), false, false); l1 = __uint_as_float(s1_[0]) + __uint_as_float(s1_[1]);
          const auto s2_ = __builtin_amdgcn_permlane32_swap(__float_as_uint(l2), __float_as_uint(l2), false, false); l2 = __uint_as_float(s2_[0]) + __uint_as_float(s2_[1]); }
        if (hh == 0) { ALX[r] = __builtin_amdgcn_rcpf(l1); ALX[32 + r] = *lamp * __builtin_amdgcn_rcpf(l2); }
        asm volatile("s_waitcnt lgkmcnt(0)" ::: "memory");
        float ss[16], a1[16], a2[16];
#pragma unroll
        for (int g = 0; g < 4; ++g) {
            const f32x4 x1 = *(const f32x4*)(ALX + 8 * g + 4 * hh), x2 = *(const f32x4*)(ALX + 32 + 8 * g + 4 * hh);
#pragma unroll
            for (int j = 0; j < 4; ++j) { a1[4 * g + j] = x1[j]; a2[4 * g + j] = x2[j]; ss[4 * g + j] = 0.f; }
        }
#pragma unroll
        for (int t = 0; t < 4; ++t) {
            __builtin_amdgcn_sched_barrier(0);
#pragma unroll
            for (int i = 0; i < 16; ++i) { const float o = O1[t][i] * a1[i] - O2[t][i] * a2[i]; O1[t][i] = o; ss[i] += o * o; }
        }
        __builtin_amdgcn_sched_barrier(0);
#pragma unroll
        for (int i = 0; i < 16; ++i) {
#pragma unroll
            for (int of = 1; of < 32; of <<= 1) ss[i] += __shfl_xor(ss[i], of);
            ss[i] = __builtin_amdgcn_rsqf(ss[i] * (1.f / 128.f) + 1e-6f) * (1.f - LAM_INIT);
        }
        int zo = 0; asm volatile("" : "+v"(zo));
        bf16_t* obase = (bf16_t*)(ws + WS_R2) + (qbase + 32 * w) * 1024 + 512 + h * 128;
        const unsigned ooff = (unsigned)((4 * hh + zo) * 1024 + r);
        const float* sw = p.subln_w + r + zo;
#pragma unroll
        for (int t = 0; t < 4; ++t) {
            const float wv = sw[32 * t];
#pragma unroll
            for (int i = 0; i < 16; ++i) obase[ooff + ((i & 3) + 8 * (i >> 2)) * 1024 + 32 * t] = f2bf(O1[t][i] * ss[i] * wv);
        }
    }
}

DI void mixer_phase(const Params& p) {
    const int bid = blockIdx.x;
#ifndef NO_SCAN
    if (bid < 48) { const bool sm = bid >= 16; const int j = sm ? bid - 16 : bid;
#pragma unroll 1
        for (int rep = 0; rep < SREP; ++rep) gdn_scan(p, sm, j >> 2, j & 3); }
#endif
    unsigned* ctl = (unsigned*)(p.ws + WS_CTL);
    int* sidx = (int*)(dyn_smem + L_IDX);
    for (;;) {
        __syncthreads();
        if (threadIdx.x == 0) *sidx = (int)atomicAdd(ctl, 1u);
        __syncthreads();
        const int idx0 = __builtin_amdgcn_readfirstlane(*sidx);
        if (idx0 >= (32 + 512) * AREP) break;
        const int idx = idx0 % (32 + 512);
#ifndef NO_ATTN
        attn_item(p, idx, (const float*)ctl + 1);
#endif
    }
}


#define XB_TMO      128
#define XB_XCNT(j)  (256  + 64 * (j))
#define XB_XSUB(j)  (1280 + 64 * (j))
#define XB_XGEN(j)  (2304 + 64 * (j))
#define XB_TOP      3328
#define XB_TOPGEN   3392
#define XCD_BAR_WORDS 3456
#define XB_SPIN_CAP (1u << 20)
#define LAS __attribute__((address_space(3)))
DI unsigned xb_ld(unsigned* p) { return __hip_atomic_load(p, __ATOMIC_RELAXED, __HIP_MEMORY_SCOPE_AGENT); }
DI unsigned xb_add(unsigned* p, unsigned v) { return __hip_atomic_fetch_add(p, v, __ATOMIC_RELAXED, __HIP_MEMORY_SCOPE_AGENT); }
DI unsigned xb_xcc_id() { return (unsigned)__builtin_amdgcn_s_getreg((3 << 11) | 20) & 0xFu; }
#define XB_SPIN(cond, bar) do { unsigned _sp = 0; while (cond) { __builtin_amdgcn_s_sleep(1); \
    if ((++_sp & 255u) == 0u) { if (xb_ld(&(bar)[XB_TMO])) break; if (_sp > XB_SPIN_CAP) { atomicAdd(&(bar)[XB_TMO], 1u); break; } } } } while (0)
struct XcdBarrier { unsigned* bar; unsigned x; volatile LAS unsigned* st; };
DI XcdBarrier xcd_barrier_post(unsigned* bar, volatile LAS unsigned* st) {
    XcdBarrier b; b.bar = bar; b.x = xb_xcc_id(); b.st = st;
    if (threadIdx.x == 0) (void)xb_add(&bar[XB_XCNT(b.x)], 1u);
    return b;
}
DI void xcd_barrier_complete(unsigned* bar, unsigned x, unsigned& nloc, unsigned& nx) {
    const unsigned G = gridDim.x * gridDim.y * gridDim.z;
    unsigned sum, cnt, mine, sp = 0u;
    for (;;) {
        sum = 0u; cnt = 0u; mine = 0u;
#pragma unroll
        for (unsigned j = 0; j < 16; ++j) { const unsigned c = xb_ld(&bar[XB_XCNT(j)]); sum += c; cnt += (c > 0u) ? 1u : 0u; mine = (j == x) ? c : mine; }
        if (sum == G) break;
        __builtin_amdgcn_s_sleep(1);
        if ((++sp & 255u) == 0u) { if (xb_ld(&bar[XB_TMO])) break; if (sp > XB_SPIN_CAP) { atomicAdd(&bar[XB_TMO], 1u); break; } }
    }
    nloc = mine > 0u ? mine : 1u; nx = cnt > 0u ? cnt : 1u;
}
DI void xcd_barrier(const XcdBarrier& b) {
    asm volatile("s_waitcnt vmcnt(0)" ::: "memory");
    __syncthreads();
    if (threadIdx.x == 0) {
        unsigned* bar = b.bar;
        __builtin_amdgcn_s_waitcnt(0);
        unsigned nloc = b.st[0], nx = b.st[1];
        if (nloc == 0u) { xcd_barrier_complete(bar, b.x, nloc, nx); b.st[0] = nloc; b.st[1] = nx; }
        const unsigned old = xb_add(&bar[XB_XSUB(b.x)], 1u);
        const unsigned gen = old / nloc;
        if (old + 1u == (gen + 1u) * nloc) {
            __builtin_amdgcn_fence(__ATOMIC_RELEASE, "agent");
            asm volatile("s_waitcnt vmcnt(0)" ::: "memory");
            const unsigned og = xb_add(&bar[XB_TOP], 1u);
            const unsigned tg = og / nx;
            if (og + 1u == (tg + 1u) * nx) xb_add(&bar[XB_TOPGEN], 1u);
            else XB_SPIN(xb_ld(&bar[XB_TOPGEN]) == tg, bar);
            __builtin_amdgcn_fence(__ATOMIC_ACQUIRE, "agent");
            xb_add(&bar[XB_XGEN(b.x)], 1u);
            asm volatile("s_waitcnt vmcnt(0)" ::: "memory");
        } else {
            XB_SPIN(xb_ld(&bar[XB_XGEN(b.x)]) == gen, bar);
            __builtin_amdgcn_fence(__ATOMIC_ACQUIRE, "agent");
            asm volatile("s_waitcnt vmcnt(0)" ::: "memory");
        }
    }
    __syncthreads();
}

__global__ void __launch_bounds__(512, 2) fwd_kernel(Params p) {
    cg::grid_group grid = cg::this_grid();
    volatile LAS unsigned* xst = (volatile LAS unsigned*)(dyn_smem + LDS_BYTES - 16);
    if (threadIdx.x == 0) { xst[0] = 0u; xst[1] = 0u; }
    __syncthreads();
    const XcdBarrier xb = xcd_barrier_post((unsigned*)(p.ws + WS_BAR), xst);
    if (p.phase_lo > 1000) grid.sync();
    const bool all = p.phase_hi - p.phase_lo > 1;
#define PHASE(i, body) if (p.phase_lo <= (i) && (i) < p.phase_hi) { body; if (all && (i) + 1 < p.phase_hi) xcd_barrier(xb); }
    PHASE(0, phase_prep(p))
    PHASE(1, gemm_phase<1>(p))
    PHASE(2, gdn_prep_phase(p))
    PHASE(3, mixer_phase(p))
    PHASE(4, gemm_phase<2>(p))
    PHASE(5, ln_phase<0>(p))
    PHASE(6, gemm_phase<3>(p))
    PHASE(7, fixup_phase(p))
    PHASE(8, gemm_phase<4>(p))
    PHASE(9, ln_phase<1>(p))
}

extern "C" void kernel_launch(void* const* d_in, const int* in_sizes, int n_in, void* d_out, int out_size, void* d_ws, size_t ws_size, hipStream_t stream) {
    static int grid = 0;
    if (grid == 0) {
        if (n_in != 23 || (size_t)out_size != O_END || ws_size < WS_END2) { fprintf(stderr, "kernel_launch: unexpected sizes n_in %d out %d ws %zu (need %zu)\n", n_in, out_size, ws_size, (size_t)WS_END2); grid = -1; return; }
        int dev = 0, cus = 0, per_cu = 0;
        hipGetDevice(&dev);
        hipDeviceGetAttribute(&cus, hipDeviceAttributeMultiprocessorCount, dev);
        if (hipFuncSetAttribute((const void*)fwd_kernel, hipFuncAttributeMaxDynamicSharedMemorySize, LDS_BYTES) != hipSuccess) { fprintf(stderr, "kernel_launch: hipFuncSetAttribute failed\n"); grid = -1; return; }
        hipOccupancyMaxActiveBlocksPerMultiprocessor(&per_cu, (const void*)fwd_kernel, 512, LDS_BYTES);
        if (per_cu < 1) { fprintf(stderr, "kernel_launch: occupancy query says %d\n", per_cu); per_cu = 1; }
        (void)hipGetLastError();
        grid = cus * 1;
    }
    if (grid < 0) return;
    Params p{};
    const float** f = (const float**)&p;
    for (int i = 0; i < 23; ++i) f[i] = (const float*)d_in[i];
    p.out = (float*)d_out; p.ws = (unsigned char*)d_ws; p.phase_lo = 0; p.phase_hi = 10;
    if (hipMemsetAsync((unsigned char*)d_ws + WS_BAR, 0, 16384, stream) != hipSuccess) { fprintf(stderr, "kernel_launch: memset failed\n"); return; }
    void* args[] = {&p};
    hipError_t e = hipLaunchCooperativeKernel((const void*)fwd_kernel, dim3(grid), dim3(512), args, LDS_BYTES, stream);
    if (e != hipSuccess) fprintf(stderr, "cooperative launch failed: %s (grid %d)\n", hipGetErrorString(e), grid);
}
```

Baseline: 2.237 ms.

## Store pre-norm residuals in bf16, pipeline attention PV, move sample GDN prep into mixer

```diff
diff --git a/kernel.hip b/kernel.hip
--- a/kernel.hip
+++ b/kernel.hip
@@ -276,8 +276,8 @@
 #define SA(b, h) (SHM + ((b) * 2 + (h)) * HT)
 #define SB(b, h) (SHM + (4 + (b) * 2 + (h)) * HT)
 #define STAGE(P, BASE, br, kt) do { const bf16_t* _gb = (BASE) + ((long)(br) * K + (long)(kt) * BK); \
-      __builtin_amdgcn_global_load_lds((const unsigned*)(_gb + so0), (unsigned*)((char*)(P) + threadIdx.x * 16), 16, 0, 0); \
-      __builtin_amdgcn_global_load_lds((const unsigned*)(_gb + 64 * K + so0), (unsigned*)((char*)(P) + threadIdx.x * 16 + 8192), 16, 0, 0); } while (0)
+      __builtin_amdgcn_global_load_lds((const unsigned*)(_gb + so0), (unsigned*)((char*)(P) + wlds), 16, 0, 0); \
+      __builtin_amdgcn_global_load_lds((const unsigned*)(_gb + 64 * K + so0), (unsigned*)((char*)(P) + wlds + 8192), 16, 0, 0); } while (0)
 #define LDA(dst, b, h) for (int m = 0; m < 4; ++m) for (int k = 0; k < 2; ++k) \
     dst[m][k] = *reinterpret_cast<const bf16x8*>((char*)SA(b, h) + lds_byte(wr * 64 + m * 16 + fr, k * 32 + fq * 8))
 #define LDB(dst, b, h) for (int n = 0; n < 2; ++n) for (int k = 0; k < 2; ++k) \
@@ -295,6 +295,7 @@
     const int wid = threadIdx.x >> 6, lane = threadIdx.x & 63, wr = wid >> 2, wc = wid & 3, fr = lane & 15, fq = lane >> 4;
     unsigned so0;
     { int _r, _c; stage_rc(threadIdx.x * 16, _r, _c); so0 = (unsigned)(_r * K + _c); }
+    const int wlds = __builtin_amdgcn_readfirstlane((int)(threadIdx.x >> 6) << 10);
 #pragma unroll
     for (int a = 0; a < 2; ++a)
 #pragma unroll
@@ -438,14 +439,18 @@
 
 template <int WHICH> DI void epi_res_half(const Params& p, int pm, int pn, int ai) {
     const int tid = opaque_tid(), brow = pm * BM + ai * 128, bcol = pn * BM;
+    bf16_t* dst = (bf16_t*)(p.ws + (WHICH == 0 ? WS_R1 : WS_R2));
+    const bf16_t* X1B = (const bf16_t*)(p.ws + WS_R3);
 #pragma unroll 4
     for (int i = 0; i < 16; ++i) {
         const int id = tid + 512 * i, r = id >> 6, c4 = (id & 63) * 4, row = brow + r;
         const f32x4 v = *(const f32x4*)(CT + r * CST + c4);
-        float* o = p.out + O_Y + (size_t)row * D + bcol + c4;
-        const float* rs = WHICH == 0 ? xrow_ptr(p, row) + bcol + c4 : o;
-        const f32x4 x = *(const f32x4*)rs;
-        *(f32x4*)o = x * ALPHA + v;
+        f32x4 x;
+        if (WHICH == 0) x = *(const f32x4*)(xrow_ptr(p, row) + bcol + c4);
+        else { const u32x2 xb = *(const u32x2*)(X1B + (size_t)row * D + bcol + c4); x = (f32x4){bflo(xb.x), bfhi(xb.x), bflo(xb.y), bfhi(xb.y)}; }
+        const f32x4 o = x * ALPHA + v;
+        u32x2 q; q.x = pk2(o.x, o.y); q.y = pk2(o.z, o.w);
+        *(u32x2*)(dst + (size_t)row * D + bcol + c4) = q;
     }
 }
 
@@ -585,20 +590,24 @@
     const int lane = threadIdx.x & 63, wave = threadIdx.x >> 6;
     const float* g = WHICH == 0 ? p.ln1_g : p.ln2_g; const float* b = WHICH == 0 ? p.ln1_b : p.ln2_b;
     bf16_t* X1B = (bf16_t*)(p.ws + WS_R3);
+    const bf16_t* PRE = (const bf16_t*)(p.ws + (WHICH == 0 ? WS_R1 : WS_R2));
     f32x4 gv[4], bv[4];
 #pragma unroll
     for (int j = 0; j < 4; ++j) { gv[j] = *(const f32x4*)(g + lane * 4 + 256 * j); bv[j] = *(const f32x4*)(b + lane * 4 + 256 * j); }
     for (int row = blockIdx.x * 8 + wave; row < M; row += gridDim.x * 8) {
-        float* xr = p.out + O_Y + (size_t)row * D;
         f32x4 v[4]; float s = 0.f;
         if (row < MP) {
 #pragma unroll
-            for (int j = 0; j < 4; ++j) v[j] = *(const f32x4*)(xr + lane * 4 + 256 * j);
+            for (int j = 0; j < 4; ++j) { const u32x2 q = *(const u32x2*)(PRE + (size_t)row * D + lane * 4 + 256 * j); v[j] = (f32x4){bflo(q.x), bfhi(q.x), bflo(q.y), bfhi(q.y)}; }
         } else {
-            const float* rs = WHICH == 0 ? p.x_s + (size_t)(row - MP) * D : xr;
             const float* cs = (const float*)(p.ws + (WHICH == 0 ? WS_CS2 : WS_CS4)) + (size_t)(row - MP) * D;
 #pragma unroll
-            for (int j = 0; j < 4; ++j) v[j] = *(const f32x4*)(rs + lane * 4 + 256 * j) * ALPHA + *(const f32x4*)(cs + lane * 4 + 256 * j);
+            for (int j = 0; j < 4; ++j) {
+                f32x4 rs;
+                if (WHICH == 0) rs = *(const f32x4*)(p.x_s + (size_t)(row - MP) * D + lane * 4 + 256 * j);
+                else { const u32x2 q = *(const u32x2*)(X1B + (size_t)row * D + lane * 4 + 256 * j); rs = (f32x4){bflo(q.x), bfhi(q.x), bflo(q.y), bfhi(q.y)}; }
+                v[j] = rs * ALPHA + *(const f32x4*)(cs + lane * 4 + 256 * j);
+            }
         }
 #pragma unroll
         for (int j = 0; j < 4; ++j) s += (v[j].x + v[j].y) + (v[j].z + v[j].w);
@@ -609,8 +618,8 @@
 #pragma unroll
         for (int j = 0; j < 4; ++j) {
             const f32x4 o = v[j] * rstd * gv[j] + bv[j];
-            *(f32x4*)(xr + lane * 4 + 256 * j) = o;
             if (WHICH == 0) { u32x2 q; q.x = pk2(o.x, o.y); q.y = pk2(o.z, o.w); *(u32x2*)(X1B + (size_t)row * D + lane * 4 + 256 * j) = q; }
+            else *(f32x4*)(p.out + O_Y + (size_t)row * D + lane * 4 + 256 * j) = o;
         }
     }
 }
@@ -664,7 +673,7 @@
 constexpr int L_QKS = 0, L_WS = 64 * QKST * 2;
 static_assert(L_GC + 1024 <= LDS_BYTES, "gdn prep LDS");
 
-DI void gdn_prep_phase(const Params& p) {
+DI void gdn_prep_item(const Params& p, const int item) {
     unsigned char* ws = p.ws;
     float* QKVf = (float*)(dyn_smem + L_QKV); float* AM = (float*)(dyn_smem + L_AM);
     bf16_t* KN = (bf16_t*)(dyn_smem + L_KN); bf16_t* QN = (bf16_t*)(dyn_smem + L_QN);
@@ -673,26 +682,6 @@
     const bf16_t* HQKV = (const bf16_t*)(ws + WS_R2);
     const float* AB = (const float*)(ws + WS_AB);
     float* DL = (float*)(ws + WS_DL);
-    for (int r = blockIdx.x; r < MS; r += gridDim.x) {
-        const int tid = opaque_tid(), b = r >> 5, t = r & 31, pos = PAST + t;
-        const float* cs = (const float*)(ws + WS_CS1) + (size_t)r * NH1;
-        if (t >= TS - 3) { for (int c = tid; c < 1536; c += 512) p.out[O_CQS + (size_t)(b * 3 + t - (TS - 3)) * 1536 + c] = cs[c]; }
-        {
-            const int which = tid >> 8, pr = tid & 255, hd = pr >> 6, mp = (pr >> 5) & 1, d = pr & 31, col = hd * 128 + mp * 64 + d;
-            const float2 csn = ((const float2*)(ws + WS_ROPE))[pos * 32 + d];
-            const float x1 = cs[2048 + which * 512 + col], x2 = cs[2048 + which * 512 + col + 32];
-            const float y1 = x1 * csn.x - x2 * csn.y, y2 = x2 * csn.x + x1 * csn.y;
-            if (which == 0) { const float qs = 0.125f * 1.4426950408889634f; bf16_t* QB = (bf16_t*)(ws + WS_R4) + ((size_t)MP + r) * 512; QB[col] = f2bf(y1 * qs); QB[col + 32] = f2bf(y2 * qs); }
-            else { float* ko = p.out + O_KS + (size_t)r * 512; ko[col] = y1; ko[col + 32] = y2;
-                   bf16_t* kk = (bf16_t*)(ws + WS_R5) + ((size_t)MP + (size_t)b * TKS + pos) * 512; kk[col] = f2bf(y1); kk[col + 32] = f2bf(y2); }
-        }
-        {
-            const float vv = cs[3072 + tid];
-            p.out[O_VS + (size_t)r * 512 + tid] = vv;
-            ((bf16_t*)(ws + WS_R6))[VT_S_OFF + ((size_t)((b * 4 + (tid >> 7)) * 128 + (tid & 127)) * TKS + pos)] = f2bf(vv);
-        }
-    }
-    for (int item = blockIdx.x; item < NITEM; item += gridDim.x) {
         const int tid = opaque_tid(), lane = tid & 63, wave = __builtin_amdgcn_readfirstlane(tid >> 6), fr = lane & 15, fq = lane >> 4;
         int h, b, c, row0, valid; bool samp;
         if (item < 2048) { h = item & 3; c = (item >> 2) & 127; b = item >> 9; row0 = b * TP + c * 64; valid = 64; samp = false; }
@@ -948,7 +937,31 @@
                 *(u32x4*)(QKf + (size_t)f * 8) = (u32x4){lo.x, lo.y, hi.x, hi.y};
             }
         }
-    }
+    __syncthreads();
+}
+
+DI void gdn_prep_phase(const Params& p) {
+    unsigned char* ws = p.ws;
+    for (int r = blockIdx.x; r < MS; r += gridDim.x) {
+        const int tid = opaque_tid(), b = r >> 5, t = r & 31, pos = PAST + t;
+        const float* cs = (const float*)(ws + WS_CS1) + (size_t)r * NH1;
+        if (t >= TS - 3) { for (int c = tid; c < 1536; c += 512) p.out[O_CQS + (size_t)(b * 3 + t - (TS - 3)) * 1536 + c] = cs[c]; }
+        {
+            const int which = tid >> 8, pr = tid & 255, hd = pr >> 6, mp = (pr >> 5) & 1, d = pr & 31, col = hd * 128 + mp * 64 + d;
+            const float2 csn = ((const float2*)(ws + WS_ROPE))[pos * 32 + d];
+            const float x1 = cs[2048 + which * 512 + col], x2 = cs[2048 + which * 512 + col + 32];
+            const float y1 = x1 * csn.x - x2 * csn.y, y2 = x2 * csn.x + x1 * csn.y;
+            if (which == 0) { const float qs = 0.125f * 1.4426950408889634f; bf16_t* QB = (bf16_t*)(ws + WS_R4) + ((size_t)MP + r) * 512; QB[col] = f2bf(y1 * qs); QB[col + 32] = f2bf(y2 * qs); }
+            else { float* ko = p.out + O_KS + (size_t)r * 512; ko[col] = y1; ko[col + 32] = y2;
+                   bf16_t* kk = (bf16_t*)(ws + WS_R5) + ((size_t)MP + (size_t)b * TKS + pos) * 512; kk[col] = f2bf(y1); kk[col + 32] = f2bf(y2); }
+        }
+        {
+            const float vv = cs[3072 + tid];
+            p.out[O_VS + (size_t)r * 512 + tid] = vv;
+            ((bf16_t*)(ws + WS_R6))[VT_S_OFF + ((size_t)((b * 4 + (tid >> 7)) * 128 + (tid & 127)) * TKS + pos)] = f2bf(vv);
+        }
+    }
+    for (int item = blockIdx.x; item < 2048; item += gridDim.x) gdn_prep_item(p, item);
 }
 
 constexpr int OPB_B = 57344, L_OBUF = 2 * OPB_B, OST = 132;
@@ -1078,7 +1091,7 @@
         for (int j = 0; j < 4; ++j) So[(size_t)(16 * dt + 4 * fq + j) * 128 + 16 * w + fr] = S[dt][j];
 }
 
-constexpr int L_KT = 0, L_VT = 2 * 16384, L_ALX = L_VT + 2 * 16384, L_IDX = L_ALX + 8 * 2 * 32 * 4, L_QF = L_IDX + 256;
+constexpr int L_KT = 0, L_VT = 2 * 16384, L_ALX = L_VT + 3 * 16384, L_IDX = L_ALX + 8 * 2 * 32 * 4, L_QF = L_IDX + 256;
 static_assert(L_QF + 8 * 8 * 1024 <= LDS_BYTES, "attn LDS");
 DI int crow32(int i, int hh) { return (i & 3) + 8 * (i >> 2) + 4 * hh; }
 
@@ -1091,7 +1104,6 @@
     else { const int j = idx - 32; samp = false; qb = 31 - (j >> 4); b = (j & 15) >> 2; h = j & 3; qbase = (size_t)b * TP + qb * 256; kbase = (size_t)b * TP; ntiles = 4 * qb + 4; lastw = 4 * qb + (w >> 1); active = true;
            vtb = (const bf16_t*)(ws + WS_R6) + (size_t)((b * 4 + h) * 128) * TP; vstride = TP; }
     const bf16_t* KALL = (const bf16_t*)(ws + WS_R5) + kbase * 512 + h * 128;
-    float* ALX = (float*)(dyn_smem + L_ALX) + w * 64;
     bf16_t* QF = (bf16_t*)(dyn_smem + L_QF) + w * 8 * 64 * 8;
     {
         const bf16_t* qp = (const bf16_t*)(ws + WS_R4) + (qbase + 32 * w + r) * 512 + h * 128 + 8 * hh;
@@ -1106,7 +1118,7 @@
 #pragma unroll
         for (int i = 0; i < 16; ++i) { O1[t][i] = 0.f; O2[t][i] = 0.f; }
     float m1 = -1e30f, m2 = -1e30f, l1 = 0.f, l2 = 0.f;
-    auto stage_tile = [&](int kt_, int buf_) {
+    auto stage_tile = [&](int kt_, int buf_, int vbuf_) {
         int ln = lane; asm volatile("" : "+v"(ln));
         const int krow_ = ln >> 4, vrow_ = ln >> 3;
         const unsigned kx = (ln & 15) ^ krow_, vx = (ln & 7) ^ (vrow_ >> 1);
@@ -1118,12 +1130,12 @@
             const bf16_t* vbase = vtb + (size_t)(8 * i) * vstride + (size_t)kt_ * 64;
             const unsigned ko = klane + ((kx ^ ((4 * i) & 15)) * 8), vo = vlane + ((vx ^ ((4 * i) & 7)) * 8);
             __builtin_amdgcn_global_load_lds((const unsigned*)(kbase + ko), (unsigned*)(dyn_smem + L_KT + buf_ * 16384 + i * 1024 + ln * 16), 16, 0, 0);
-            __builtin_amdgcn_global_load_lds((const unsigned*)(vbase + vo), (unsigned*)(dyn_smem + L_VT + buf_ * 16384 + i * 1024 + ln * 16), 16, 0, 0);
+            __builtin_amdgcn_global_load_lds((const unsigned*)(vbase + vo), (unsigned*)(dyn_smem + L_VT + vbuf_ * 16384 + i * 1024 + ln * 16), 16, 0, 0);
         }
     };
     const int ky = hh ^ (r & 15), vzh = ((r >> 1) & 7) ^ hh;
     __syncthreads();
-    stage_tile(0, 0);
+    stage_tile(0, 0, 0);
     asm volatile("s_waitcnt vmcnt(0)" ::: "memory");
     __syncthreads();
     if (active) {
@@ -1149,74 +1161,109 @@
             if (mp == 0) m1 = mx; else m2 = mx;
         }
     }
+    const bool roleY = w >= 4;
+    bf16x8 PA[2], PB[2];
+    float tm1 = -1e30f, tm2 = -1e30f;
+    int vcur = 0, vprev = 2;
+#define ATT_QK(SUB, MP, SC) do { \
+        _Pragma("unroll") for (int s_ = 0; s_ < 4; ++s_) { \
+            const bf16x8 ka_ = *(const bf16x8*)(Kb + (SUB) * 32 * 256 + ((((MP) * 8 + 2 * s_) ^ ky) * 16)); \
+            const bf16x8 qf_ = *(const bf16x8*)(QF + (((MP) * 4 + s_) * 64 + lane) * 8); \
+            SC = MFMA32(ka_, qf_, s_ == 0 ? zero16 : SC); } } while (0)
+#define ATT_SM(SC, P, MM, LL, TM, MSK) do { \
+        float ps_ = 0.f, tq_ = TM; const float mr_ = MM + MSK; \
+        _Pragma("unroll") for (int i_ = 0; i_ < 16; ++i_) { tq_ = fmaxf(tq_, SC[i_]); SC[i_] = __builtin_amdgcn_exp2f(SC[i_] - mr_); ps_ += SC[i_]; } \
+        TM = MSK != 0.f ? TM : tq_; \
+        LL += ps_; \
+        _Pragma("unroll") for (int sp_ = 0; sp_ < 2; ++sp_) { \
+            u32x4 a_; a_.x = pk2(SC[8 * sp_], SC[8 * sp_ + 1]); a_.y = pk2(SC[8 * sp_ + 2], SC[8 * sp_ + 3]); a_.z = pk2(SC[8 * sp_ + 4], SC[8 * sp_ + 5]); a_.w = pk2(SC[8 * sp_ + 6], SC[8 * sp_ + 7]); \
+            P[sp_] = __builtin_bit_cast(bf16x8, a_); } } while (0)
+#define ATT_PV2(VB, SUB, P1, P2) do { \
+        _Pragma("unroll") for (int sp_ = 0; sp_ < 2; ++sp_) \
+            _Pragma("unroll") for (int t_ = 0; t_ < 4; ++t_) { \
+                const bf16x8 vb_ = *(const bf16x8*)((VB) + t_ * 32 * 128 + (((4 * (SUB) + 2 * sp_) ^ vzh) * 16)); \
+                O1[t_] = MFMA32(P1[sp_], vb_, O1[t_]); O2[t_] = MFMA32(P2[sp_], vb_, O2[t_]); } } while (0)
+#define ATT_QS(SUB, MSK) do { \
+        f32x16 scA, scB; \
+        ATT_QK(SUB, 0, scA); \
+        __builtin_amdgcn_sched_barrier(0); \
+        ATT_QK(SUB, 1, scB); \
+        ATT_SM(scA, PA, m1, l1, tm1, MSK); \
+        __builtin_amdgcn_sched_barrier(0); \
+        ATT_SM(scB, PB, m2, l2, tm2, MSK); \
+        __builtin_amdgcn_sched_barrier(0); } while (0)
+#define ATT_CHECK() do { \
+        const auto s1_ = __builtin_amdgcn_permlane32_swap(__float_as_uint(tm1), __float_as_uint(tm1), false, false); tm1 = fmaxf(__uint_as_float(s1_[0]), __uint_as_float(s1_[1])); \
+        const auto s2_ = __builtin_amdgcn_permlane32_swap(__float_as_uint(tm2), __float_as_uint(tm2), false, false); tm2 = fmaxf(__uint_as_float(s2_[0]), __uint_as_float(s2_[1])); \
+        const float n1 = tm1 > m1 + 8.f ? tm1 : m1, n2 = tm2 > m2 + 8.f ? tm2 : m2; \
+        if (__any((n1 != m1) || (n2 != m2))) { \
+            const float al1 = __builtin_amdgcn_exp2f(m1 - n1), al2 = __builtin_amdgcn_exp2f(m2 - n2); \
+            l1 *= al1; l2 *= al2; m1 = n1; m2 = n2; \
+            const int ln_ = __builtin_amdgcn_mbcnt_hi(~0u, __builtin_amdgcn_mbcnt_lo(~0u, 0u)), r_ = ln_ & 31, hh_ = ln_ >> 5; \
+            float* alx_ = (float*)(dyn_smem + L_ALX) + w * 64; \
+            if (hh_ == 0) { alx_[r_] = al1; alx_[32 + r_] = al2; } \
+            asm volatile("s_waitcnt lgkmcnt(0)" ::: "memory"); \
+            _Pragma("unroll") for (int g = 0; g < 4; ++g) { \
+                const f32x4 a1 = *(const f32x4*)(alx_ + 8 * g + 4 * hh_), a2 = *(const f32x4*)(alx_ + 32 + 8 * g + 4 * hh_); \
+                _Pragma("unroll") for (int t = 0; t < 4; ++t) \
+                    _Pragma("unroll") for (int j = 0; j < 4; ++j) { O1[t][4 * g + j] *= a1[j]; O2[t][4 * g + j] *= a2[j]; } } \
+            asm volatile("s_waitcnt lgkmcnt(0)" ::: "memory"); } \
+        tm1 = -1e30f; tm2 = -1e30f; } while (0)
+    f32x16 zero16;
+#pragma unroll
+    for (int i = 0; i < 16; ++i) zero16[i] = 0.f;
+    if (!roleY) {
 #pragma unroll 1
-    for (int kt = 0; kt < ntiles; ++kt) {
-        const bool nxt = kt + 1 < ntiles;
-        if (nxt) stage_tile(kt + 1, (kt + 1) & 1);
-        if (active && kt <= lastw) {
-            const unsigned char* Kb = dyn_smem + L_KT + (kt & 1) * 16384 + r * 256; const unsigned char* Vb = dyn_smem + L_VT + (kt & 1) * 16384 + r * 128;
-            const float msk1 = (samp && kt == 64) ? 1e30f : 0.f;
-            f32x16 scA, scB; bf16x8 PA[2], PB[2];
-            float tm1 = -1e30f, tm2 = -1e30f;
-#define ATT_QK(SUB, MP, SC) do { \
-                _Pragma("unroll") for (int s_ = 0; s_ < 4; ++s_) { \
-                    const bf16x8 ka_ = *(const bf16x8*)(Kb + (SUB) * 32 * 256 + ((((MP) * 8 + 2 * s_) ^ ky) * 16)); \
-                    const bf16x8 qf_ = *(const bf16x8*)(QF + (((MP) * 4 + s_) * 64 + lane) * 8); \
-                    SC = MFMA32(ka_, qf_, s_ == 0 ? zero16 : SC); } } while (0)
-#define ATT_SM(SC, P, MM, LL, TM, MSK) do { \
-                float ps_ = 0.f, tq_ = TM; const float mr_ = MM + MSK; \
-                _Pragma("unroll") for (int i_ = 0; i_ < 16; ++i_) { tq_ = fmaxf(tq_, SC[i_]); SC[i_] = __builtin_amdgcn_exp2f(SC[i_] - mr_); ps_ += SC[i_]; } \
-                TM = MSK != 0.f ? TM : tq_; \
-                LL += ps_; \
-                _Pragma("unroll") for (int sp_ = 0; sp_ < 2; ++sp_) { \
-                    u32x4 a_; a_.x = pk2(SC[8 * sp_], SC[8 * sp_ + 1]); a_.y = pk2(SC[8 * sp_ + 2], SC[8 * sp_ + 3]); a_.z = pk2(SC[8 * sp_ + 4], SC[8 * sp_ + 5]); a_.w = pk2(SC[8 * sp_ + 6], SC[8 * sp_ + 7]); \
-                    P[sp_] = __builtin_bit_cast(bf16x8, a_); } } while (0)
-#define ATT_PV2(SUB, P1, P2) do { \
-                _Pragma("unroll") for (int sp_ = 0; sp_ < 2; ++sp_) \
-                    _Pragma("unroll") for (int t_ = 0; t_ < 4; ++t_) { \
-                        const bf16x8 vb_ = *(const bf16x8*)(Vb + t_ * 32 * 128 + (((4 * (SUB) + 2 * sp_) ^ vzh) * 16)); \
-                        O1[t_] = MFMA32(P1[sp_], vb_, O1[t_]); O2[t_] = MFMA32(P2[sp_], vb_, O2[t_]); } } while (0)
-            f32x16 zero16;
-#pragma unroll
-            for (int i = 0; i < 16; ++i) zero16[i] = 0.f;
+        for (int kt = 0; kt < ntiles; ++kt) {
+            const int vnext = vcur == 2 ? 0 : vcur + 1;
+            if (kt + 1 < ntiles) stage_tile(kt + 1, (kt + 1) & 1, vnext);
+            const unsigned char* Kb = dyn_smem + L_KT + (kt & 1) * 16384 + r * 256;
+            const unsigned char* Vb = dyn_smem + L_VT + vcur * 16384 + r * 128;
+            if (active && kt <= lastw) {
+                const float msk1 = (samp && kt == 64) ? 1e30f : 0.f;
 #pragma unroll 1
-            for (int sub = 0; sub < 2; ++sub) {
-                const float msk = sub ? msk1 : 0.f;
-                ATT_QK(sub, 0, scA);
-                __builtin_amdgcn_sched_barrier(0);
-                ATT_QK(sub, 1, scB);
-                ATT_SM(scA, PA, m1, l1, tm1, msk);
-                __builtin_amdgcn_sched_barrier(0);
-                ATT_SM(scB, PB, m2, l2, tm2, msk);
-                __builtin_amdgcn_sched_barrier(0);
-                ATT_PV2(sub, PA, PB);
-                __builtin_amdgcn_sched_barrier(0);
-            }
-            {
-                const auto s1_ = __builtin_amdgcn_permlane32_swap(__float_as_uint(tm1), __float_as_uint(tm1), false, false); tm1 = fmaxf(__uint_as_float(s1_[0]), __uint_as_float(s1_[1]));
-                const auto s2_ = __builtin_amdgcn_permlane32_swap(__float_as_uint(tm2), __float_as_uint(tm2), false, false); tm2 = fmaxf(__uint_as_float(s2_[0]), __uint_as_float(s2_[1]));
-                const float n1 = tm1 > m1 + 8.f ? tm1 : m1, n2 = tm2 > m2 + 8.f ? tm2 : m2;
-                if (__any((n1 != m1) || (n2 != m2))) {
-                    const float al1 = __builtin_amdgcn_exp2f(m1 - n1), al2 = __builtin_amdgcn_exp2f(m2 - n2);
-                    l1 *= al1; l2 *= al2; m1 = n1; m2 = n2;
-                    if (hh == 0) { ALX[r] = al1; ALX[32 + r] = al2; }
-                    asm volatile("s_waitcnt lgkmcnt(0)" ::: "memory");
-#pragma unroll
-                    for (int g = 0; g < 4; ++g) {
-                        const f32x4 a1 = *(const f32x4*)(ALX + 8 * g + 4 * hh), a2 = *(const f32x4*)(ALX + 32 + 8 * g + 4 * hh);
-#pragma unroll
-                        for (int t = 0; t < 4; ++t)
-#pragma unroll
-                            for (int j = 0; j < 4; ++j) { O1[t][4 * g + j] *= a1[j]; O2[t][4 * g + j] *= a2[j]; }
-                    }
-                    asm volatile("s_waitcnt lgkmcnt(0)" ::: "memory");
-                }
-            }
-        }
-        asm volatile("s_waitcnt vmcnt(0)" ::: "memory");
-        __syncthreads();
+                for (int sub = 0; sub < 2; ++sub) {
+                    const float msk = sub ? msk1 : 0.f;
+                    ATT_QS(sub, msk);
+                    ATT_PV2(Vb, sub, PA, PB);
+                    __builtin_amdgcn_sched_barrier(0);
+                }
+                ATT_CHECK();
+            }
+            vcur = vnext;
+            asm volatile("s_waitcnt vmcnt(0)" ::: "memory");
+            __builtin_amdgcn_s_barrier();
+        }
+    } else {
+#pragma unroll 1
+        for (int kt = 0; kt < ntiles; ++kt) {
+            const int vnext = vcur == 2 ? 0 : vcur + 1;
+            if (kt + 1 < ntiles) stage_tile(kt + 1, (kt + 1) & 1, vnext);
+            const unsigned char* Kb = dyn_smem + L_KT + (kt & 1) * 16384 + r * 256;
+            const unsigned char* Vb = dyn_smem + L_VT + vcur * 16384 + r * 128;
+            const unsigned char* Vp = dyn_smem + L_VT + vprev * 16384 + r * 128;
+            if (kt <= lastw + 1) {
+                if (kt > 0) { ATT_PV2(Vp, 1, PA, PB); __builtin_amdgcn_sched_barrier(0); }
+                if (kt <= lastw) {
+                    ATT_CHECK();
+                    ATT_QS(0, 0.f);
+                    ATT_PV2(Vb, 0, PA, PB);
+                    __builtin_amdgcn_sched_barrier(0);
+                    ATT_QS(1, 0.f);
+                }
+            }
+            vprev = vcur; vcur = vnext;
+            asm volatile("s_waitcnt vmcnt(0)" ::: "memory");
+            __builtin_amdgcn_s_barrier();
+        }
+        if (lastw == ntiles - 1) {
+            const unsigned char* Vp = dyn_smem + L_VT + vprev * 16384 + r * 128;
+            ATT_PV2(Vp, 1, PA, PB);
+        }
     }
     if (active) {
+        const int lnf = __builtin_amdgcn_mbcnt_hi(~0u, __builtin_amdgcn_mbcnt_lo(~0u, 0u)), r = lnf & 31, hh = lnf >> 5;
+        float* ALX = (float*)(dyn_smem + L_ALX) + w * 64;
         { const auto s1_ = __builtin_amdgcn_permlane32_swap(__float_as_uint(l1), __float_as_uint(l1), false, false); l1 = __uint_as_float(s1_[0]) + __uint_as_float(s1_[1]);
           const auto s2_ = __builtin_amdgcn_permlane32_swap(__float_as_uint(l2), __float_as_uint(l2), false, false); l2 = __uint_as_float(s2_[0]) + __uint_as_float(s2_[1]); }
         if (hh == 0) { ALX[r] = __builtin_amdgcn_rcpf(l1); ALX[32 + r] = *lamp * __builtin_amdgcn_rcpf(l2); }
@@ -1257,6 +1304,13 @@
 DI void mixer_phase(const Params& p) {
     const int bid = blockIdx.x;
 #ifndef NO_SCAN
+    if (bid >= 16 && bid < 48) {
+        gdn_prep_item(p, 2048 + bid - 16);
+        asm volatile("s_waitcnt vmcnt(0)" ::: "memory");
+        __builtin_amdgcn_fence(__ATOMIC_ACQUIRE, "agent");
+        asm volatile("s_waitcnt vmcnt(0)" ::: "memory");
+        __syncthreads();
+    }
     if (bid < 48) { const bool sm = bid >= 16; const int j = sm ? bid - 16 : bid;
 #pragma unroll 1
         for (int rep = 0; rep < SREP; ++rep) gdn_scan(p, sm, j >> 2, j & 3); }
```

Result: faster. 2.124 ms (-5.0%).
